# Kernel optimization log

Measured on AMD Instinct MI355X. Metric: run time of the kernel, lower is better.

Reference implementation:

```python
"""Hybrid diffusion / flow-matching backbone: 4 layers of a parallel-head-group trunk.

Inputs:
  x      (BATCH, SEQ, D_MODEL)      noisy latent tokens (flattened grid, GRID_W columns)
  c      (BATCH, D_MODEL)           conditioning vector (timestep + pooled condition)
  ctx    (BATCH, CTX_LEN, D_MODEL)  context tokens (un-noised prefix, no grid / no position)
  c_ctx  (D_MODEL,)                 learned constant modulation vector for context tokens
  plus per-layer parameters stacked along a leading DEPTH axis.
Output:
  latent stream (BATCH, SEQ, D_MODEL)

Each layer: adaLN-modulated sandwich-normed token mixing where one combined input projection
feeds four parallel head groups (Hyena order-2 long convolution, bidirectional S5 diagonal SSM,
multi-scale pooling mixer, grouped-query attention with QK-RMSNorm and 2-D axial rotary),
concatenated into one output projection; then an adaLN-modulated sandwich-normed squared-ReLU MLP.
Context tokens share all weights, are modulated by c_ctx, and only read context tokens.
"""
import math
import jax, jax.numpy as jnp
from jax import lax

D_MODEL = 1024
BATCH = 1
SEQ = 16384
DEPTH = 4

GRID_W = 64
CTX_LEN = 256
EPS = 1e-6
N_MOD = 6
D_MIX = D_MODEL
D_GROUP = D_MIX // 4
HY_WIDTH = D_GROUP
HY_ORDER = 2
HY_SHORT = 3
HY_FREQS = 16
HY_EMB = 1 + 2 * HY_FREQS
HY_FFN = 64
HY_SIN_FREQ = 1.0
HY_DECAY_MIN = 3.07
HY_DECAY_MAX = 15.35
S5_WIDTH = D_GROUP
S5_H = 16
S5_G = S5_WIDTH // S5_H
S5_P = 64
S5_DT_MIN = 0.001
S5_DT_MAX = 0.1
POOL_WIDTH = D_GROUP
POOL_WINDOWS = (2, 4, 8, 16)
POOL_GC = POOL_WIDTH // len(POOL_WINDOWS)
ATT_HEAD_DIM = 64
ATT_Q_HEADS = D_GROUP // ATT_HEAD_DIM
ATT_KV_HEADS = 2
ATT_Q_PER_KV = ATT_Q_HEADS // ATT_KV_HEADS
ATT_SCALE = 1.0 / math.sqrt(ATT_HEAD_DIM)
ROPE_AXIS_DIM = ATT_HEAD_DIM // 2
ROPE_THETA = 10000.0
Q_BLOCK = 128
D_FF = 4 * D_MODEL
IN_COLS = 3 * HY_WIDTH + S5_WIDTH + POOL_WIDTH + ATT_Q_HEADS * ATT_HEAD_DIM + 2 * ATT_KV_HEADS * ATT_HEAD_DIM
SPLIT_IDX = (3 * HY_WIDTH,
             3 * HY_WIDTH + S5_WIDTH,
             3 * HY_WIDTH + S5_WIDTH + POOL_WIDTH,
             3 * HY_WIDTH + S5_WIDTH + POOL_WIDTH + ATT_Q_HEADS * ATT_HEAD_DIM,
             3 * HY_WIDTH + S5_WIDTH + POOL_WIDTH + (ATT_Q_HEADS + ATT_KV_HEADS) * ATT_HEAD_DIM)


def rmsnorm(x, g):
    xf = x.astype(jnp.float32)
    y = xf * lax.rsqrt(jnp.mean(xf * xf, axis=-1, keepdims=True) + EPS)
    return (y * g.astype(jnp.float32)).astype(x.dtype)


def modulate(h, shift, scale):
    return h * (1 + scale) + shift


def short_conv(u, w, b):
    L = u.shape[1]
    pad = HY_SHORT // 2
    up = jnp.pad(u, ((0, 0), (pad, pad), (0, 0)))
    y = b
    for k in range(HY_SHORT):
        y = y + w[k] * up[:, k:k + L]
    return y


def hyena_kernel_spectra(L, w1, b1, w2, b2, w3, decay):
    f32 = jnp.float32
    t = jnp.arange(L, dtype=f32) / L
    freqs = jnp.arange(1, HY_FREQS + 1, dtype=f32)
    ang = 2.0 * math.pi * t[:, None] * freqs[None, :]
    feats = jnp.concatenate([t[:, None], jnp.cos(ang), jnp.sin(ang)], axis=-1)
    h = jnp.sin(HY_SIN_FREQ * (feats @ w1.astype(f32) + b1.astype(f32)))
    h = jnp.sin(HY_SIN_FREQ * (h @ w2.astype(f32) + b2.astype(f32)))
    h = (h @ w3.astype(f32)).reshape(L, HY_ORDER, 2, HY_WIDTH)
    h = h * jnp.exp(-t[:, None, None, None] * jnp.abs(decay.astype(f32))[None])
    h_fwd, h_bwd = h[:, :, 0], h[:, :, 1]
    kern = jnp.concatenate([h_fwd, jnp.zeros((1, HY_ORDER, HY_WIDTH), f32), h_bwd[:L - 1][::-1]], axis=0)
    return jnp.fft.rfft(kern, axis=0)


def fft_long_conv(z, kern_f):
    L = z.shape[1]
    Z = jnp.fft.rfft(z.astype(jnp.float32), n=2 * L, axis=1)
    return jnp.fft.irfft(Z * kern_f[None], n=2 * L, axis=1)[:, :L]


def hyena_mix(u3, conv_w, conv_b, w1, b1, w2, b2, w3, decay, fbias):
    L = u3.shape[1]
    kern_f = hyena_kernel_spectra(L, w1, b1, w2, b2, w3, decay)
    v, x1, x2 = jnp.split(short_conv(u3, conv_w, conv_b), 3, axis=-1)
    z = v.astype(jnp.float32)
    for o, gate in enumerate((x1, x2)):
        z = gate.astype(jnp.float32) * (fft_long_conv(z, kern_f[:, o]) + fbias[o].astype(jnp.float32) * z)
    return z.astype(u3.dtype)


def s5_zoh(a_re, a_im, log_dt, b_re, b_im):
    f32 = jnp.float32
    a_re, a_im = a_re.astype(f32), a_im.astype(f32)
    dt = jnp.exp(log_dt.astype(f32))[:, None]
    mag = jnp.exp(a_re * dt)
    lam_re, lam_im = mag * jnp.cos(a_im * dt), mag * jnp.sin(a_im * dt)
    den = a_re * a_re + a_im * a_im
    nr, ni = lam_re - 1.0, lam_im
    cr = (nr * a_re + ni * a_im) / den
    ci = (ni * a_re - nr * a_im) / den
    b_re, b_im = b_re.astype(f32), b_im.astype(f32)
    bb_re = cr[..., None] * b_re - ci[..., None] * b_im
    bb_im = cr[..., None] * b_im + ci[..., None] * b_re
    return lam_re, lam_im, bb_re, bb_im


def _complex_affine_combine(e1, e2):
    a1r, a1i, b1r, b1i = e1
    a2r, a2i, b2r, b2i = e2
    return (a2r * a1r - a2i * a1i,
            a2r * a1i + a2i * a1r,
            a2r * b1r - a2i * b1i + b2r,
            a2r * b1i + a2i * b1r + b2i)


def diag_scan(lam_re, lam_im, bu_re, bu_im, h0_re, h0_im, reverse):
    if h0_re is not None:
        edge = -1 if reverse else 0
        bu_re = bu_re.at[:, edge].add(lam_re * h0_re - lam_im * h0_im)
        bu_im = bu_im.at[:, edge].add(lam_re * h0_im + lam_im * h0_re)
    a_re = jnp.broadcast_to(lam_re, bu_re.shape)
    a_im = jnp.broadcast_to(lam_im, bu_im.shape)
    _, _, h_re, h_im = lax.associative_scan(_complex_affine_combine, (a_re, a_im, bu_re, bu_im), reverse=reverse, axis=1)
    return h_re, h_im


def s5_readout(h_re, h_im, c_re, c_im):
    B, L = h_re.shape[:2]
    y = jnp.einsum('blgp,ghp->blgh', h_re, c_re.astype(jnp.float32)) - jnp.einsum('blgp,ghp->blgh', h_im, c_im.astype(jnp.float32))
    return y.reshape(B, L, S5_WIDTH)


def s5_glu(y, w, b):
    g = jax.nn.gelu(y)
    return g * jax.nn.sigmoid(g @ w.astype(jnp.float32) + b.astype(jnp.float32))


def s5_mix(u_l, u_c, a_re, a_im, log_dt, b_re, b_im, c_re, c_im, d, glu_w, glu_b, need_ctx_out):
    B, L, _ = u_l.shape
    Lc = u_c.shape[1]
    ul = u_l.astype(jnp.float32)
    uc = u_c.astype(jnp.float32)
    ulg = ul.reshape(B, L, S5_G, S5_H)
    ucg = uc.reshape(B, Lc, S5_G, S5_H)
    dd = d.astype(jnp.float32)
    y_l = dd * ul
    y_c = dd * uc
    for direction in range(2):
        rev = direction == 1
        lam_re, lam_im, bb_re, bb_im = s5_zoh(a_re[direction], a_im[direction], log_dt[direction], b_re[direction], b_im[direction])
        hc_re, hc_im = diag_scan(lam_re, lam_im,
                                 jnp.einsum('blgh,gph->blgp', ucg, bb_re), jnp.einsum('blgh,gph->blgp', ucg, bb_im),
                                 None, None, rev)
        edge = 0 if rev else -1
        hl_re, hl_im = diag_scan(lam_re, lam_im,
                                 jnp.einsum('blgh,gph->blgp', ulg, bb_re), jnp.einsum('blgh,gph->blgp', ulg, bb_im),
                                 hc_re[:, edge], hc_im[:, edge], rev)
        y_l = y_l + s5_readout(hl_re, hl_im, c_re[direction], c_im[direction])
        if need_ctx_out:
            y_c = y_c + s5_readout(hc_re, hc_im, c_re[direction], c_im[direction])
    out_l = s5_glu(y_l, glu_w, glu_b).astype(u_l.dtype)
    out_c = s5_glu(y_c, glu_w, glu_b).astype(u_c.dtype) if need_ctx_out else None
    return out_l, out_c


def pool_mix(u, w, scale):
    B, L, W = u.shape
    uf = u.astype(jnp.float32)
    cs = jnp.concatenate([jnp.zeros((B, 1, W), jnp.float32), jnp.cumsum(uf, axis=1)], axis=1)
    t = jnp.arange(L)
    outs = []
    for g, win in enumerate(POOL_WINDOWS):
        csg = cs[..., g * POOL_GC:(g + 1) * POOL_GC]
        lo = jnp.clip(t - win // 2, 0, L)
        hi = jnp.clip(t + win // 2, 0, L)
        mean = (jnp.take(csg, hi, axis=1) - jnp.take(csg, lo, axis=1)) / (hi - lo).astype(jnp.float32)[None, :, None]
        outs.append(mean - uf[..., g * POOL_GC:(g + 1) * POOL_GC])
    pooled = jnp.stack(outs, axis=2)
    mixed = jnp.einsum('blgc,gcd->blgd', pooled, w.astype(jnp.float32)).reshape(B, L, W)
    return (mixed * scale.astype(jnp.float32)).astype(u.dtype)


def axial_rope_tables(rows, cols):
    inv = ROPE_THETA ** (-jnp.arange(0, ROPE_AXIS_DIM, 2, dtype=jnp.float32) / ROPE_AXIS_DIM)
    ang = jnp.concatenate([rows.astype(jnp.float32)[:, None] * inv[None, :],
                           cols.astype(jnp.float32)[:, None] * inv[None, :]], axis=-1)
    return jnp.cos(ang), jnp.sin(ang)


def apply_rope(x, cos, sin):
    xp = x.astype(jnp.float32).reshape(*x.shape[:-1], ATT_HEAD_DIM // 2, 2)
    x0, x1 = xp[..., 0], xp[..., 1]
    c = cos[None, :, None, :]
    s = sin[None, :, None, :]
    return jnp.stack([x0 * c - x1 * s, x0 * s + x1 * c], axis=-1).reshape(x.shape).astype(x.dtype)


def gqa_softmax(q, k, v):
    s = jnp.einsum('bqkgd,bskd->bkgqs', q, k).astype(jnp.float32) * ATT_SCALE
    p = jax.nn.softmax(s, axis=-1).astype(v.dtype)
    return jnp.einsum('bkgqs,bskd->bqkgd', p, v)


def attention_mix(q_l, k_l, v_l, q_c, k_c, v_c, q_gain, k_gain, rope_cos, rope_sin, need_ctx_out):
    B, L, _ = q_l.shape
    Lc = k_c.shape[1]
    heads = lambda t, h: t.reshape(t.shape[0], t.shape[1], h, ATT_HEAD_DIM)
    ql = apply_rope(rmsnorm(heads(q_l, ATT_Q_HEADS), q_gain), rope_cos, rope_sin)
    kl = apply_rope(rmsnorm(heads(k_l, ATT_KV_HEADS), k_gain), rope_cos, rope_sin)
    kc = rmsnorm(heads(k_c, ATT_KV_HEADS), k_gain)
    vl, vc = heads(v_l, ATT_KV_HEADS), heads(v_c, ATT_KV_HEADS)
    k_all = jnp.concatenate([kl, kc], axis=1)
    v_all = jnp.concatenate([vl, vc], axis=1)
    qb = ql.reshape(B, L // Q_BLOCK, Q_BLOCK, ATT_KV_HEADS, ATT_Q_PER_KV, ATT_HEAD_DIM).transpose(1, 0, 2, 3, 4, 5)
    ob = lax.map(lambda q: gqa_softmax(q, k_all, v_all), qb)
    y_l = ob.transpose(1, 0, 2, 3, 4, 5).reshape(B, L, ATT_Q_HEADS * ATT_HEAD_DIM)
    y_c = None
    if need_ctx_out:
        qc = rmsnorm(heads(q_c, ATT_Q_HEADS), q_gain).reshape(B, Lc, ATT_KV_HEADS, ATT_Q_PER_KV, ATT_HEAD_DIM)
        y_c = gqa_softmax(qc, kc, vc).reshape(B, Lc, ATT_Q_HEADS * ATT_HEAD_DIM)
    return y_l, y_c


def sq_relu_mlp(h, w1, w2):
    return jnp.square(jax.nn.relu(h @ w1)) @ w2


def token_mix_one_stream(a, s5_y, p, att_y, lp):
    y_hy = hyena_mix(a, lp["hy_conv_w"], lp["hy_conv_b"], lp["hy_ffn_w1"], lp["hy_ffn_b1"],
                     lp["hy_ffn_w2"], lp["hy_ffn_b2"], lp["hy_ffn_w3"], lp["hy_decay"], lp["hy_bias"])
    y_pool = pool_mix(p, lp["pool_w"], lp["pool_scale"])
    merged = jnp.concatenate([y_hy.astype(a.dtype), s5_y.astype(a.dtype), y_pool.astype(a.dtype), att_y.astype(a.dtype)], axis=-1)
    return merged @ lp["w_out"]


def layer(xl, xc, c, c_ctx, rope_cos, rope_sin, lp, need_ctx_out):
    mod_l = jnp.split((jax.nn.silu(c) @ lp["mod_w"] + lp["mod_b"])[:, None, :], N_MOD, axis=-1)
    mod_c = jnp.split(jax.nn.silu(c_ctx) @ lp["mod_w"] + lp["mod_b"], N_MOD, axis=-1)
    hl = modulate(rmsnorm(xl, lp["norm_pre_mix"]), mod_l[0], mod_l[1])
    hc = modulate(rmsnorm(xc, lp["norm_pre_mix"]), mod_c[0], mod_c[1])
    a_l, s_l, p_l, q_l, k_l, v_l = jnp.split(hl @ lp["w_in"], SPLIT_IDX, axis=-1)
    a_c, s_c, p_c, q_c, k_c, v_c = jnp.split(hc @ lp["w_in"], SPLIT_IDX, axis=-1)
    y_s5_l, y_s5_c = s5_mix(s_l, s_c, lp["s5_a_re"], lp["s5_a_im"], lp["s5_log_dt"], lp["s5_b_re"], lp["s5_b_im"],
                            lp["s5_c_re"], lp["s5_c_im"], lp["s5_d"], lp["s5_glu_w"], lp["s5_glu_b"], need_ctx_out)
    y_att_l, y_att_c = attention_mix(q_l, k_l, v_l, q_c, k_c, v_c, lp["att_q_norm"], lp["att_k_norm"],
                                     rope_cos, rope_sin, need_ctx_out)
    ol = token_mix_one_stream(a_l, y_s5_l, p_l, y_att_l, lp)
    xl = xl + mod_l[2] * rmsnorm(ol, lp["norm_post_mix"])
    fl = sq_relu_mlp(modulate(rmsnorm(xl, lp["norm_pre_mlp"]), mod_l[3], mod_l[4]), lp["mlp_w1"], lp["mlp_w2"])
    xl = xl + mod_l[5] * rmsnorm(fl, lp["norm_post_mlp"])
    if not need_ctx_out:
        return xl, xc
    oc = token_mix_one_stream(a_c, y_s5_c, p_c, y_att_c, lp)
    xc = xc + mod_c[2] * rmsnorm(oc, lp["norm_post_mix"])
    fc = sq_relu_mlp(modulate(rmsnorm(xc, lp["norm_pre_mlp"]), mod_c[3], mod_c[4]), lp["mlp_w1"], lp["mlp_w2"])
    xc = xc + mod_c[5] * rmsnorm(fc, lp["norm_post_mlp"])
    return xl, xc


def setup_inputs(seed: int = 0) -> dict:
    key = jax.random.key(seed)
    ks = iter(jax.random.split(key, 64))
    f32 = jnp.float32

    def nrm(shape, scale):
        return scale * jax.random.normal(next(ks), shape, f32)

    def gain(shape):
        return 1.0 + nrm(shape, 0.05)

    x = nrm((BATCH, SEQ, D_MODEL), 1.0)
    c = nrm((BATCH, D_MODEL), 1.0)
    ctx = nrm((BATCH, CTX_LEN, D_MODEL), 1.0)
    c_ctx = nrm((D_MODEL,), 1.0)
    mod_w = nrm((DEPTH, D_MODEL, N_MOD * D_MODEL), 0.5 * D_MODEL ** -0.5)
    mod_b = nrm((DEPTH, N_MOD * D_MODEL), 0.02)
    norm_pre_mix = gain((DEPTH, D_MODEL))
    norm_post_mix = gain((DEPTH, D_MODEL))
    norm_pre_mlp = gain((DEPTH, D_MODEL))
    norm_post_mlp = gain((DEPTH, D_MODEL))
    w_in = nrm((DEPTH, D_MODEL, IN_COLS), D_MODEL ** -0.5)
    w_out = nrm((DEPTH, D_MIX, D_MODEL), D_MIX ** -0.5)
    hy_conv_w = nrm((DEPTH, HY_SHORT, 3 * HY_WIDTH), HY_SHORT ** -0.5)
    hy_conv_b = nrm((DEPTH, 3 * HY_WIDTH), 0.02)
    hy_ffn_w1 = nrm((DEPTH, HY_EMB, HY_FFN), HY_EMB ** -0.5)
    hy_ffn_b1 = nrm((DEPTH, HY_FFN), 0.1)
    hy_ffn_w2 = nrm((DEPTH, HY_FFN, HY_FFN), HY_FFN ** -0.5)
    hy_ffn_b2 = nrm((DEPTH, HY_FFN), 0.1)
    hy_ffn_w3 = nrm((DEPTH, HY_FFN, HY_ORDER * 2 * HY_WIDTH), 0.05 * HY_FFN ** -0.5)
    hy_decay = jnp.linspace(HY_DECAY_MIN, HY_DECAY_MAX, HY_WIDTH, dtype=f32)[None, None, None, :] + nrm((DEPTH, HY_ORDER, 2, HY_WIDTH), 0.1)
    hy_bias = nrm((DEPTH, HY_ORDER, HY_WIDTH), 0.1)
    s5_a_re = -0.5 + nrm((DEPTH, 2, S5_G, S5_P), 0.01)
    s5_a_im = math.pi * jnp.arange(S5_P, dtype=f32)[None, None, None, :] + nrm((DEPTH, 2, S5_G, S5_P), 0.01)
    s5_log_dt = math.log(S5_DT_MIN) + jax.random.uniform(next(ks), (DEPTH, 2, S5_G), f32) * (math.log(S5_DT_MAX) - math.log(S5_DT_MIN))
    s5_b_re = nrm((DEPTH, 2, S5_G, S5_P, S5_H), (2 * S5_H) ** -0.5)
    s5_b_im = nrm((DEPTH, 2, S5_G, S5_P, S5_H), (2 * S5_H) ** -0.5)
    s5_c_re = nrm((DEPTH, 2, S5_G, S5_H, S5_P), (2 * S5_P) ** -0.5)
    s5_c_im = nrm((DEPTH, 2, S5_G, S5_H, S5_P), (2 * S5_P) ** -0.5)
    s5_d = nrm((DEPTH, S5_WIDTH), 0.5)
    s5_glu_w = nrm((DEPTH, S5_WIDTH, S5_WIDTH), S5_WIDTH ** -0.5)
    s5_glu_b = nrm((DEPTH, S5_WIDTH), 0.02)
    pool_w = nrm((DEPTH, len(POOL_WINDOWS), POOL_GC, POOL_GC), POOL_GC ** -0.5)
    pool_scale = 1.0 + nrm((DEPTH, POOL_WIDTH), 0.1)
    att_q_norm = gain((DEPTH, ATT_HEAD_DIM))
    att_k_norm = gain((DEPTH, ATT_HEAD_DIM))
    mlp_w1 = nrm((DEPTH, D_MODEL, D_FF), D_MODEL ** -0.5)
    mlp_w2 = nrm((DEPTH, D_FF, D_MODEL), D_FF ** -0.5)
    return {"x": x, "c": c, "ctx": ctx, "c_ctx": c_ctx, "mod_w": mod_w, "mod_b": mod_b,
            "norm_pre_mix": norm_pre_mix, "norm_post_mix": norm_post_mix,
            "norm_pre_mlp": norm_pre_mlp, "norm_post_mlp": norm_post_mlp,
            "w_in": w_in, "w_out": w_out, "hy_conv_w": hy_conv_w, "hy_conv_b": hy_conv_b,
            "hy_ffn_w1": hy_ffn_w1, "hy_ffn_b1": hy_ffn_b1, "hy_ffn_w2": hy_ffn_w2, "hy_ffn_b2": hy_ffn_b2,
            "hy_ffn_w3": hy_ffn_w3, "hy_decay": hy_decay, "hy_bias": hy_bias,
            "s5_a_re": s5_a_re, "s5_a_im": s5_a_im, "s5_log_dt": s5_log_dt,
            "s5_b_re": s5_b_re, "s5_b_im": s5_b_im, "s5_c_re": s5_c_re, "s5_c_im": s5_c_im,
            "s5_d": s5_d, "s5_glu_w": s5_glu_w, "s5_glu_b": s5_glu_b,
            "pool_w": pool_w, "pool_scale": pool_scale, "att_q_norm": att_q_norm, "att_k_norm": att_k_norm,
            "mlp_w1": mlp_w1, "mlp_w2": mlp_w2}


def reference(x, c, ctx, c_ctx, mod_w, mod_b, norm_pre_mix, norm_post_mix, norm_pre_mlp, norm_post_mlp,
              w_in, w_out, hy_conv_w, hy_conv_b, hy_ffn_w1, hy_ffn_b1, hy_ffn_w2, hy_ffn_b2, hy_ffn_w3,
              hy_decay, hy_bias, s5_a_re, s5_a_im, s5_log_dt, s5_b_re, s5_b_im, s5_c_re, s5_c_im, s5_d,
              s5_glu_w, s5_glu_b, pool_w, pool_scale, att_q_norm, att_k_norm, mlp_w1, mlp_w2):
    L = x.shape[1]
    ROWS = L // GRID_W
    rows = jnp.repeat(jnp.arange(ROWS, dtype=jnp.int32), GRID_W)
    cols = jnp.tile(jnp.arange(GRID_W, dtype=jnp.int32), ROWS)
    rope_cos, rope_sin = axial_rope_tables(rows, cols)
    xl, xc = x, ctx
    for i in range(DEPTH):
        lp = {"mod_w": mod_w[i], "mod_b": mod_b[i],
              "norm_pre_mix": norm_pre_mix[i], "norm_post_mix": norm_post_mix[i],
              "norm_pre_mlp": norm_pre_mlp[i], "norm_post_mlp": norm_post_mlp[i],
              "w_in": w_in[i], "w_out": w_out[i], "hy_conv_w": hy_conv_w[i], "hy_conv_b": hy_conv_b[i],
              "hy_ffn_w1": hy_ffn_w1[i], "hy_ffn_b1": hy_ffn_b1[i], "hy_ffn_w2": hy_ffn_w2[i],
              "hy_ffn_b2": hy_ffn_b2[i], "hy_ffn_w3": hy_ffn_w3[i], "hy_decay": hy_decay[i], "hy_bias": hy_bias[i],
              "s5_a_re": s5_a_re[i], "s5_a_im": s5_a_im[i], "s5_log_dt": s5_log_dt[i],
              "s5_b_re": s5_b_re[i], "s5_b_im": s5_b_im[i], "s5_c_re": s5_c_re[i], "s5_c_im": s5_c_im[i],
              "s5_d": s5_d[i], "s5_glu_w": s5_glu_w[i], "s5_glu_b": s5_glu_b[i],
              "pool_w": pool_w[i], "pool_scale": pool_scale[i],
              "att_q_norm": att_q_norm[i], "att_k_norm": att_k_norm[i],
              "mlp_w1": mlp_w1[i], "mlp_w2": mlp_w2[i]}
        xl, xc = layer(xl, xc, c, c_ctx, rope_cos, rope_sin, lp, i < DEPTH - 1)
    return xl
```

## Files before the change

### kernel.hip

```cpp
#include <hip/hip_runtime.h>
#include <hip/hip_cooperative_groups.h>
#include <cstdio>
#include <cstdint>
namespace cg = cooperative_groups;

__device__ __forceinline__ int lndv(int i) { asm volatile("" : "+v"(i)); return i; }
__device__ __forceinline__ int lnds(int i) { asm volatile("" : "+v"(i)); return __builtin_amdgcn_readfirstlane(i); }
__device__ __forceinline__ int tid_of(int wave_s) { int z = 0; asm volatile("" : "+v"(z)); return (wave_s << 6) + (int)__builtin_amdgcn_mbcnt_hi(~0u, __builtin_amdgcn_mbcnt_lo(~0u, (unsigned)z)); }
namespace pg8 {
#define PG8_LAS __attribute__((address_space(3)))
typedef unsigned short bf16_t;
typedef short bf16x8 __attribute__((ext_vector_type(8)));
typedef float f32x4 __attribute__((ext_vector_type(4)));
typedef unsigned u32x4 __attribute__((ext_vector_type(4)));
constexpr int BM = 256, BK = 64, HALF = 128, HTB = HALF * BK * 2  , STAGE_BYTES = 8 * HTB, NXCD = 8, WGM = 8;

__host__ __device__ __forceinline__ int lds_byte(int r, int c) { const int st = (r >> 4) * 2 + (c >> 5), rr = r & 15, cc = c & 31, ob = rr * 64 + cc * 2; return st * 1024 + (ob ^ (((ob >> 9) & 1) << 5)); }
__host__ __device__ __forceinline__ void stage_rc(int b, int& R, int& C) { const int st = b / 1024, sb = b % 1024, swz = sb ^ (((sb >> 9) & 1) << 5); R = (st >> 1) * 16 + swz / 64; C = (st & 1) * 32 + (swz % 64) / 2; }
__host__ __device__ __forceinline__ int perm32(int rho) { const int n = rho >> 4, i = rho & 15; return 8 * (i >> 2) + 4 * n + (i & 3); }

struct Unit { int pm, pn; };
struct Gemm { const bf16_t* A; const bf16_t* Bt; int M, N, K, tid; };

struct StaticOrder {
    int nM, nN, nwg, G, c;
    __host__ __device__ void init(int M, int N, int G_, int c_) { nM = M / BM; nN = N / BM; nwg = nM * nN; G = G_; c = c_; }
    __host__ __device__ bool next(int i, Unit& u) const {
        const long L = (long)i * G + c; if (L >= nwg) return false;
        int wgid = (int)L; { const int q = nwg / NXCD, r = nwg % NXCD, xcd = wgid % NXCD, off = wgid / NXCD; wgid = (xcd < r ? xcd * (q + 1) : r * (q + 1) + (xcd - r) * q) + off; }
        const int nig = WGM * nN, gid = wgid / nig, fm = gid * WGM, gsz = (nM - fm) < WGM ? (nM - fm) : WGM;
        u.pm = fm + ((wgid % nig) % gsz); u.pn = (wgid % nig) / gsz; return true;
    }
    __device__ __forceinline__ void a_ready(const Unit&) const {}
    __device__ __forceinline__ void done(const Unit&) const {}
};

__device__ __forceinline__ unsigned cvt_pk_bf16(float lo, float hi) { unsigned r; asm volatile("v_cvt_pk_bf16_f32 %0, %1, %2" : "=v"(r) : "v"(lo), "v"(hi)); return r; }

template <int ACT> struct EpiBf16 {
    static constexpr bool PERM = true, AFTER_DRAIN = false;
    bf16_t* O; int ldc;
    __device__ __forceinline__ void operator()(const f32x4 (&acc)[2][2][4][2], const Unit& u, int wr, int wc, int fr, int fq) const {
        const int row0 = u.pm * BM + wr * 64 + fr, col0 = u.pn * BM + wc * 32 + 8 * fq;
#pragma unroll
        for (int ai = 0; ai < 2; ++ai)
#pragma unroll
            for (int m = 0; m < 4; ++m) { bf16_t* rowp = O + (size_t)(row0 + ai * HALF + m * 16) * ldc + col0;
#pragma unroll
                for (int bj = 0; bj < 2; ++bj) { f32x4 v0 = acc[ai][bj][m][0], v1 = acc[ai][bj][m][1];
                    if (ACT == 1) {
#pragma unroll
                        for (int e = 0; e < 4; ++e) { float a = v0[e] > 0.f ? v0[e] : 0.f; v0[e] = a * a; float b = v1[e] > 0.f ? v1[e] : 0.f; v1[e] = b * b; } }
                    u32x4 w; w.x = cvt_pk_bf16(v0[0], v0[1]); w.y = cvt_pk_bf16(v0[2], v0[3]); w.z = cvt_pk_bf16(v1[0], v1[1]); w.w = cvt_pk_bf16(v1[2], v1[3]);
                    *(u32x4*)(rowp + bj * HALF) = w; } }
    }
};
struct EpiSumsq {
    static constexpr bool PERM = true, AFTER_DRAIN = false;
    bf16_t* O; int ldc; float* ss;
    __device__ __forceinline__ void operator()(const f32x4 (&acc)[2][2][4][2], const Unit& u, int wr, int wc, int fr, int fq) const {
        const int row0 = u.pm * BM + wr * 64 + fr, col0 = u.pn * BM + wc * 32 + 8 * fq;
#pragma unroll
        for (int ai = 0; ai < 2; ++ai)
#pragma unroll
            for (int m = 0; m < 4; ++m) { const int row = row0 + ai * HALF + m * 16; bf16_t* rowp = O + (size_t)row * ldc + col0; float s = 0.f;
#pragma unroll
                for (int bj = 0; bj < 2; ++bj) { const f32x4 v0 = acc[ai][bj][m][0], v1 = acc[ai][bj][m][1];
                    s += (v0[0] * v0[0] + v0[1] * v0[1]) + (v0[2] * v0[2] + v0[3] * v0[3]) + (v1[0] * v1[0] + v1[1] * v1[1]) + (v1[2] * v1[2] + v1[3] * v1[3]);
                    u32x4 w; w.x = cvt_pk_bf16(v0[0], v0[1]); w.y = cvt_pk_bf16(v0[2], v0[3]); w.z = cvt_pk_bf16(v1[0], v1[1]); w.w = cvt_pk_bf16(v1[2], v1[3]);
                    *(u32x4*)(rowp + bj * HALF) = w; }
                s += __shfl_xor(s, 16); s += __shfl_xor(s, 32);
                if (fq == 0) atomicAdd(ss + row, s); }
    }
};
struct EpiFilt {
    static constexpr bool PERM = false, AFTER_DRAIN = false;
    float* F; const float* decay;
    __device__ __forceinline__ void operator()(const f32x4 (&acc)[2][2][4][2], const Unit& u, int wr, int wc, int fr, int fq) const {
        const int row0 = u.pm * BM + wr * 64 + fr, col0 = u.pn * BM + wc * 32 + 4 * fq;
#pragma unroll
        for (int bj = 0; bj < 2; ++bj)
#pragma unroll
            for (int n = 0; n < 2; ++n) {
                const int cb = col0 + bj * HALF + n * 16;
                const f32x4 dc = *(const f32x4*)(decay + cb);
#pragma unroll
                for (int e = 0; e < 4; ++e) { const int col = cb + e; const float ad = __builtin_fabsf(dc[e]);
                    float* fp = F + (size_t)((((col & 255) * 2 + (col >> 9)) * 2) + ((col >> 8) & 1)) * 16384;
#pragma unroll
                    for (int ai = 0; ai < 2; ++ai)
#pragma unroll
                        for (int m = 0; m < 4; ++m) { const int r = row0 + ai * HALF + m * 16; const float t = (float)r * (1.0f / 16384.0f);
                            fp[r] = acc[ai][bj][m][n][e] * expf(-t * ad); } } }
    }
};

template <class Epi, class Sched, bool ALIGN_EPI = false, bool SP2 = false>
__device__ __forceinline__ void gemm_phase(PG8_LAS unsigned char* lds, const Gemm g, const Sched& S, const Epi& E) {
    const int tid = g.tid, wid = __builtin_amdgcn_readfirstlane(tid >> 6), lane = tid & 63, wr = wid >> 2, wc = wid & 3, fr = lane & 15, fq = lane >> 4;
    const int K = g.K, nt = K / BK;
    unsigned voffA[2], voffB[2];
#pragma unroll
    for (int i = 0; i < 2; ++i) { int R, C; stage_rc(tid * 16 + i * 8192, R, C); const int Rb = Epi::PERM ? ((R & ~31) + perm32(R & 31)) : R;
        voffA[i] = (unsigned)(R * K + C) * 2u; voffB[i] = (unsigned)(Rb * K + C) * 2u; }
    const size_t kstep = (size_t)(BK * 2);
    const size_t hstep = (size_t)HALF * K * 2;
    const size_t tstep = 2 * hstep;
    const unsigned ldsw = (unsigned)wid * 1024u;
    const int aoff = lds_byte(wr * 64 + fr, fq * 8), boff = lds_byte(wc * 32 + fr, fq * 8);
#define PG8_SA(b, h) (((b) * 2 + (h)) * HTB)
#define PG8_SB(b, h) ((4 + (b) * 2 + (h)) * HTB)
#define PG8_STAGE(bufoff, gbase, voff) do { _Pragma("unroll") for (int _i = 0; _i < 2; ++_i) \
        __builtin_amdgcn_global_load_lds((const unsigned*)((const char*)(gbase) + (voff)[_i]), (PG8_LAS unsigned*)(lds + (bufoff) + ldsw + _i * 8192), 16, 0, 0); } while (0)
#define PG8_LDA(dst, b, h) do { _Pragma("unroll") for (int m = 0; m < 4; ++m) _Pragma("unroll") for (int k = 0; k < 2; ++k) dst[m][k] = *(const PG8_LAS bf16x8*)(lds + PG8_SA(b, h) + aoff + m * 2048 + k * 1024); } while (0)
#define PG8_LDB(dst, b, h) do { _Pragma("unroll") for (int n = 0; n < 2; ++n) _Pragma("unroll") for (int k = 0; k < 2; ++k) dst[n][k] = *(const PG8_LAS bf16x8*)(lds + PG8_SB(b, h) + boff + n * 2048 + k * 1024); } while (0)
#define PG8_MMA(ai, bj, At, Bt) do { __builtin_amdgcn_s_setprio(1); _Pragma("unroll") for (int m = 0; m < 4; ++m) _Pragma("unroll") for (int n = 0; n < 2; ++n) _Pragma("unroll") for (int k = 0; k < 2; ++k) \
        acc[ai][bj][m][n] = __builtin_amdgcn_mfma_f32_16x16x32_bf16(Bt[n][k], At[m][k], acc[ai][bj][m][n], 0, 0, 0); __builtin_amdgcn_s_setprio(0); } while (0)
#define PG8_WAIT_V(n) asm volatile("s_waitcnt vmcnt(" #n ")" ::: "memory")
#define PG8_WAIT_L(n) asm volatile("s_waitcnt lgkmcnt(" #n ")" ::: "memory")
#define PG8_BAR __builtin_amdgcn_s_barrier()
#define PG8_SCHED __builtin_amdgcn_sched_barrier(0)
    Unit cur, nxt; int ui = 0;
    if (!S.next(0, cur)) return;
    f32x4 acc[2][2][4][2];
#pragma unroll
    for (int a = 0; a < 2; ++a)
#pragma unroll
        for (int b = 0; b < 2; ++b)
#pragma unroll
            for (int m = 0; m < 4; ++m)
#pragma unroll
                for (int n = 0; n < 2; ++n) acc[a][b][m][n] = (f32x4){0.f, 0.f, 0.f, 0.f};
    bf16x8 At[4][2], B0[2][2], B1[2][2];
    const char* cA = (const char*)g.A + (size_t)cur.pm * tstep; const char* cB = (const char*)g.Bt + (size_t)cur.pn * tstep;
    S.a_ready(cur);
    if constexpr (SP2) {
        PG8_STAGE(PG8_SB(0, 0), cB, voffB); PG8_STAGE(PG8_SB(0, 1), cB + hstep, voffB); PG8_STAGE(PG8_SA(0, 0), cA, voffA); PG8_STAGE(PG8_SA(0, 1), cA + hstep, voffA);
        if (wr == 1) PG8_BAR;
        PG8_WAIT_V(2); PG8_BAR;
        PG8_STAGE(PG8_SB(1, 0), cB + kstep, voffB); PG8_STAGE(PG8_SA(1, 0), cA + kstep, voffA); PG8_STAGE(PG8_SB(1, 1), cB + hstep + kstep, voffB);
        PG8_WAIT_V(6); PG8_BAR;
    } else {
        PG8_STAGE(PG8_SB(0, 0), cB, voffB); PG8_STAGE(PG8_SA(0, 0), cA, voffA); PG8_STAGE(PG8_SB(0, 1), cB + hstep, voffB); PG8_STAGE(PG8_SA(0, 1), cA + hstep, voffA);
        if (wr == 1) PG8_BAR;
        PG8_WAIT_V(4); PG8_BAR;
        PG8_STAGE(PG8_SB(1, 0), cB + kstep, voffB); PG8_STAGE(PG8_SA(1, 0), cA + kstep, voffA); PG8_STAGE(PG8_SB(1, 1), cB + hstep + kstep, voffB);
        PG8_WAIT_V(6); PG8_BAR;
    }
    for (;;) {
        const bool has_next = S.next(ui + 1, nxt);
        const char* nA = has_next ? (const char*)g.A + (size_t)nxt.pm * tstep : cA; const char* nB = has_next ? (const char*)g.Bt + (size_t)nxt.pn * tstep : cB;
        for (int t = 0; t < nt; t += 2) {
            const bool last = (t == nt - 2);
            const char* a1 = cA + (size_t)(t + 1) * kstep;
            const char* a2 = last ? nA : cA + (size_t)(t + 2) * kstep; const char* b2 = last ? nB : cB + (size_t)(t + 2) * kstep;
            const char* a3 = a2 + kstep; const char* b3 = b2 + kstep;
            if (last && has_next) S.a_ready(nxt);
            if constexpr (SP2) {
            PG8_LDB(B0, 0, 0); PG8_LDB(B1, 0, 1); PG8_SCHED; PG8_LDA(At, 0, 0); PG8_STAGE(PG8_SA(1, 1), a1 + hstep, voffA);
            PG8_WAIT_V(8); PG8_WAIT_L(0); PG8_BAR; PG8_MMA(0, 0, At, B0); PG8_MMA(0, 1, At, B1); PG8_BAR; PG8_SCHED;
            PG8_LDA(At, 0, 1); PG8_STAGE(PG8_SB(0, 0), b2, voffB); PG8_STAGE(PG8_SB(0, 1), b2 + hstep, voffB); PG8_STAGE(PG8_SA(0, 0), a2, voffA);
            PG8_WAIT_V(8); PG8_WAIT_L(0); PG8_BAR; PG8_MMA(1, 0, At, B0); PG8_MMA(1, 1, At, B1); PG8_BAR; PG8_SCHED;
            PG8_LDB(B0, 1, 0); PG8_LDB(B1, 1, 1); PG8_SCHED; PG8_LDA(At, 1, 0); PG8_STAGE(PG8_SA(0, 1), a2 + hstep, voffA);
            PG8_WAIT_V(8); PG8_WAIT_L(0); PG8_BAR; PG8_MMA(0, 0, At, B0); PG8_MMA(0, 1, At, B1); PG8_BAR; PG8_SCHED;
            PG8_LDA(At, 1, 1); PG8_STAGE(PG8_SB(1, 0), b3, voffB); PG8_STAGE(PG8_SB(1, 1), b3 + hstep, voffB); PG8_STAGE(PG8_SA(1, 0), a3, voffA);
            PG8_WAIT_V(8); PG8_WAIT_L(0); PG8_BAR; PG8_MMA(1, 0, At, B0); PG8_MMA(1, 1, At, B1); PG8_BAR; PG8_SCHED;
            } else {
            PG8_LDB(B0, 0, 0); PG8_SCHED; PG8_LDA(At, 0, 0); PG8_STAGE(PG8_SA(1, 1), a1 + hstep, voffA);
            PG8_WAIT_L(8); PG8_BAR; PG8_WAIT_L(0); PG8_MMA(0, 0, At, B0); PG8_BAR; PG8_SCHED;
            PG8_LDB(B1, 0, 1); PG8_STAGE(PG8_SB(0, 0), b2, voffB);
            PG8_BAR; PG8_WAIT_L(0); PG8_MMA(0, 1, At, B1); PG8_BAR;
            PG8_LDA(At, 0, 1); PG8_STAGE(PG8_SA(0, 0), a2, voffA);
            PG8_BAR; PG8_WAIT_L(0); PG8_MMA(1, 0, At, B0); PG8_BAR; PG8_SCHED;
            PG8_STAGE(PG8_SB(0, 1), b2 + hstep, voffB);
            PG8_WAIT_V(6); PG8_BAR; PG8_MMA(1, 1, At, B1); PG8_BAR;
            PG8_LDB(B0, 1, 0); PG8_SCHED; PG8_LDA(At, 1, 0); PG8_STAGE(PG8_SA(0, 1), a2 + hstep, voffA);
            PG8_WAIT_L(8); PG8_BAR; PG8_WAIT_L(0); PG8_MMA(0, 0, At, B0); PG8_BAR; PG8_SCHED;
            PG8_LDB(B1, 1, 1); PG8_STAGE(PG8_SB(1, 0), b3, voffB);
            PG8_BAR; PG8_WAIT_L(0); PG8_MMA(0, 1, At, B1); PG8_BAR;
            PG8_LDA(At, 1, 1); PG8_STAGE(PG8_SA(1, 0), a3, voffA);
            PG8_BAR; PG8_WAIT_L(0); PG8_MMA(1, 0, At, B0); PG8_BAR; PG8_SCHED;
            PG8_STAGE(PG8_SB(1, 1), b3 + hstep, voffB);
            PG8_WAIT_V(6); PG8_BAR; PG8_MMA(1, 1, At, B1); PG8_BAR;
            }
        }
        if constexpr (ALIGN_EPI) { if (wr == 0) PG8_BAR; }
        if constexpr (!Epi::AFTER_DRAIN) { E(acc, cur, wr, wc, fr, fq); S.done(cur); }
        if (!has_next) break;
#pragma unroll
        for (int a = 0; a < 2; ++a)
#pragma unroll
            for (int b = 0; b < 2; ++b)
#pragma unroll
                for (int m = 0; m < 4; ++m)
#pragma unroll
                    for (int n = 0; n < 2; ++n) acc[a][b][m][n] = (f32x4){0.f, 0.f, 0.f, 0.f};
        cur = nxt; cA = nA; cB = nB; ++ui;
        if constexpr (ALIGN_EPI) { if (wr == 1) PG8_BAR; }
    }
    PG8_WAIT_V(0);
    if constexpr (!ALIGN_EPI) { if (wr == 0) PG8_BAR; }
    PG8_BAR;
    if constexpr (Epi::AFTER_DRAIN) { E.fused(acc, cur, wr, wc, fr, fq, lds, wid, lane); S.done(cur); }
#undef PG8_SA
#undef PG8_SB
#undef PG8_STAGE
#undef PG8_LDA
#undef PG8_LDB
#undef PG8_MMA
#undef PG8_WAIT_V
#undef PG8_WAIT_L
#undef PG8_BAR
#undef PG8_SCHED
}
}
#define LAS __attribute__((address_space(3)))
typedef unsigned short bf16_t;
typedef short bf16x8 __attribute__((ext_vector_type(8)));
typedef float f32x4 __attribute__((ext_vector_type(4)));
typedef float f32x2 __attribute__((ext_vector_type(2)));
typedef float f32x16 __attribute__((ext_vector_type(16)));
typedef unsigned u32x4 __attribute__((ext_vector_type(4)));
typedef unsigned u32x2 __attribute__((ext_vector_type(2)));

constexpr int LCTX = 256, LSEQ = 16384, R = LCTX + LSEQ;
constexpr int DM = 1024, NIN = 1792, FF = 4096, NLAYER = 4;
constexpr int NFFT = 16384;
constexpr int NCH = R / 16;
constexpr float EPS = 1e-6f;
constexpr float QSCALE = 0.125f * 1.4426950408889634f;
constexpr size_t KiB = 1024, MiB = 1024 * 1024;
constexpr size_t WS_SS1 = 0, WS_SS2 = 128 * KiB, WS_MODV = 256 * KiB, WS_TW = 512 * KiB, WS_LAMT = 640 * KiB, WS_H2C = 704 * KiB;
constexpr size_t WS_BAR = 768 * KiB;
constexpr size_t WS_XC = 1 * MiB;
constexpr size_t WS_WIN = 2 * MiB, WS_WOUT = 6 * MiB, WS_W1 = 8 * MiB, WS_W2 = 16 * MiB, WS_W3T = 24 * MiB, WS_GLUT = 24 * MiB + 512 * KiB;
constexpr size_t WS_S5M = 25 * MiB;
constexpr size_t WS_KCT = 33 * MiB;
constexpr size_t WS_H2L = 34 * MiB;
constexpr size_t WS_H = 38 * MiB;
constexpr size_t WS_VXT = 38 * MiB, WS_Z2T = 62 * MiB;
constexpr size_t WS_OL = 71 * MiB;
constexpr size_t WS_SC = 71 * MiB, WS_HIN = WS_SC + (size_t)32 * NCH * 128 * 4;
constexpr size_t WS_U = 104 * MiB, WS_MERGED = 161 * MiB, WS_QN = 194 * MiB, WS_GBUF = WS_QN, WS_KN = 203 * MiB, WS_FILT = 208 * MiB, WS_Z1 = 272 * MiB;
constexpr size_t WS_HID = 104 * MiB;
constexpr size_t WS_ROPE = 288 * MiB;
constexpr size_t WS_END = 292 * MiB;
constexpr int LDS_BYTES = 138 * 1024, XB_LDS_OFF = 137 * 1024;

struct P { const float* in[37]; float* out; unsigned char* ws; int lo, hi; };
__device__ __forceinline__ int lnd(int i) { asm volatile("" : "+v"(i)); return __builtin_amdgcn_readfirstlane(i); }
#define PIN(i) (p.in[lnd(i)])
__device__ __forceinline__ unsigned char* lndp(unsigned char* q) { unsigned lo = (unsigned)(uintptr_t)q, hi = (unsigned)((uintptr_t)q >> 32); asm volatile("" : "+v"(lo), "+v"(hi)); lo = __builtin_amdgcn_readfirstlane(lo); hi = __builtin_amdgcn_readfirstlane(hi); return (unsigned char*)(((uintptr_t)hi << 32) | (uintptr_t)lo); }


__device__ __forceinline__ unsigned f2bf(float f) { unsigned u = __builtin_bit_cast(unsigned, f); return (u + 0x7fffu + ((u >> 16) & 1u)) >> 16; }
__device__ __forceinline__ unsigned pk2(float lo, float hi) { return f2bf(lo) | (f2bf(hi) << 16); }
__device__ __forceinline__ float bflo(unsigned w) { return __builtin_bit_cast(float, w << 16); }
__device__ __forceinline__ float bfhi(unsigned w) { return __builtin_bit_cast(float, w & 0xffff0000u); }
__device__ __forceinline__ float bf1(bf16_t b) { return __builtin_bit_cast(float, (unsigned)b << 16); }
__device__ __forceinline__ float wave_sum(float v) {
#pragma unroll
    for (int o = 1; o < 64; o <<= 1) v += __shfl_xor(v, o);
    return v;
}
__device__ __forceinline__ f32x2 cmul(f32x2 a, f32x2 b) { return (f32x2){a.x * b.x - a.y * b.y, a.x * b.y + a.y * b.x}; }
__device__ __forceinline__ f32x2 cmulc(f32x2 a, f32x2 b) { return (f32x2){a.x * b.x + a.y * b.y, a.y * b.x - a.x * b.y}; }
__device__ __forceinline__ f32x2 cconj(f32x2 a) { return (f32x2){a.x, -a.y}; }

__device__ __forceinline__ void pro_mod(const int wave_s_, const P& p, LAS unsigned char* lds) { unsigned char* const wsb = lndp(p.ws); const int tidx_ = tid_of(wave_s_); const int bidx_ = lnds((int)blockIdx.x);
    const float* c = PIN(1); const float* cc = PIN(3); const float* mw = PIN(4); const float* mb = PIN(5);
    float* modv = (float*)(wsb + WS_MODV);
    LAS float* red = (LAS float*)lds;
    const int tid = tidx_, cq = tid & 15, ks = tid >> 4;
    for (int item = bidx_; item < 4 * 96; item += gridDim.x) {
        const int layer = item / 96, n0 = (item % 96) * 64;
        f32x4 aL = {0.f, 0.f, 0.f, 0.f}, aC = {0.f, 0.f, 0.f, 0.f};
        const float* wp = mw + ((size_t)layer * 1024 + ks * 32) * 6144 + n0 + 4 * cq;
        for (int k = 0; k < 32; ++k) {
            const float cv = c[ks * 32 + k], xv = cc[ks * 32 + k];
            const float sl = cv / (1.f + expf(-cv)), sc = xv / (1.f + expf(-xv));
            const f32x4 w = *(const f32x4*)(wp + (size_t)k * 6144);
            aL += w * sl; aC += w * sc;
        }
        LAS float* r = red + (ks * 16 + cq) * 8;
        r[0] = aL[0]; r[1] = aL[1]; r[2] = aL[2]; r[3] = aL[3]; r[4] = aC[0]; r[5] = aC[1]; r[6] = aC[2]; r[7] = aC[3];
        __syncthreads();
        if (tid < 128) { const int cq2 = tid & 15, j = tid >> 4; float s = 0.f;
            for (int k2 = 0; k2 < 32; ++k2) s += red[(k2 * 16 + cq2) * 8 + j];
            const int n = n0 + 4 * cq2 + (j & 3), stream = j >> 2;
            modv[(layer * 2 + stream) * 6144 + n] = s + mb[layer * 6144 + n]; }
        __syncthreads();
    }
}
__device__ __forceinline__ void pro_tables(const int wave_s_, const P& p) { unsigned char* const wsb = lndp(p.ws); const int tidx_ = tid_of(wave_s_); const int bidx_ = lnds((int)blockIdx.x);
    const int gt = bidx_ * 512 + tidx_, GT = gridDim.x * 512;
    f32x2* tw = (f32x2*)(wsb + WS_TW);
    for (int t = gt; t <= 8192; t += GT) { float s, c; sincospif((float)t * (1.0f / 8192.0f), &s, &c); tw[t] = (f32x2){c, -s}; }
    f32x2* rope = (f32x2*)(wsb + WS_ROPE);
    for (int i = gt; i < LSEQ * 32; i += GT) { const int t = i >> 5, j = i & 31; const int pos = j < 16 ? (t >> 6) : (t & 63);
        const float inv = powf(10000.0f, -(float)(2 * (j & 15)) / 32.0f); const float ang = (float)pos * inv; float s, c; sincosf(ang, &s, &c); rope[i] = (f32x2){c, s}; }
}
__device__ __forceinline__ void ew_phase(const int wave_s_, const P& p, int mode, int layer) { unsigned char* const wsb = lndp(p.ws); const int tidx_ = tid_of(wave_s_); const int bidx_ = lnds((int)blockIdx.x);
    const int lane = tidx_ & 63, wave = tidx_ >> 6;
    const int gw = bidx_ * 8 + wave, NGW = gridDim.x * 8;
    const float* modv = (const float*)(wsb + WS_MODV);
    const float* ss = (const float*)(wsb + (mode == 1 ? WS_SS1 : WS_SS2));
    const bf16_t* OL = (const bf16_t*)(wsb + WS_OL);
    bf16_t* H = (bf16_t*)(wsb + WS_H);
    float* xc = (float*)(wsb + WS_XC);
    const float* gpost = (mode == 1 ? PIN(7) : PIN(9)) + layer * 1024;
    const int gi = mode == 1 ? 2 : 5;
    const bool donorm = !(mode == 2 && layer == NLAYER - 1);
    const int nl = mode == 2 ? layer + 1 : layer;
    const float* gpre = (mode == 1 ? PIN(8) : PIN(6)) + (donorm ? nl : 0) * 1024;
    const int shi = mode == 1 ? 3 : 0, sci = mode == 1 ? 4 : 1;
    for (int row = gw; row < R; row += NGW) {
        const int stream = row < LCTX ? 1 : 0;
        float* xp = row < LCTX ? xc + (size_t)row * 1024 : p.out + (size_t)(row - LCTX) * 1024;
        const float* src = mode == 0 ? (row < LCTX ? PIN(2) + (size_t)row * 1024 : PIN(0) + (size_t)(row - LCTX) * 1024) : xp;
        f32x4 v[4];
#pragma unroll
        for (int j = 0; j < 4; ++j) v[j] = *(const f32x4*)(src + j * 256 + lane * 4);
        if (mode != 0) {
            const float rs = rsqrtf(ss[row] * (1.0f / 1024.0f) + EPS);
            const float* mg = modv + (layer * 2 + stream) * 6144 + gi * 1024;
#pragma unroll
            for (int j = 0; j < 4; ++j) { const int col = j * 256 + lane * 4;
                const f32x4 g = *(const f32x4*)(mg + col) * *(const f32x4*)(gpost + col) * rs;
                const u32x2 o = *(const u32x2*)(OL + (size_t)row * 1024 + col);
                v[j] += g * (f32x4){bflo(o.x), bfhi(o.x), bflo(o.y), bfhi(o.y)}; }
        }
#pragma unroll
        for (int j = 0; j < 4; ++j) *(f32x4*)(xp + j * 256 + lane * 4) = v[j];
        if (donorm) {
            float s = 0.f;
#pragma unroll
            for (int j = 0; j < 4; ++j) s += (v[j][0] * v[j][0] + v[j][1] * v[j][1]) + (v[j][2] * v[j][2] + v[j][3] * v[j][3]);
            s = wave_sum(s);
            const float rstd = rsqrtf(s * (1.0f / 1024.0f) + EPS);
            const float* msh = modv + (nl * 2 + stream) * 6144 + shi * 1024; const float* msc = modv + (nl * 2 + stream) * 6144 + sci * 1024;
#pragma unroll
            for (int j = 0; j < 4; ++j) { const int col = j * 256 + lane * 4;
                const f32x4 y = v[j] * rstd * *(const f32x4*)(gpre + col) * (*(const f32x4*)(msc + col) + 1.0f) + *(const f32x4*)(msh + col);
                u32x2 w; w.x = pk2(y[0], y[1]); w.y = pk2(y[2], y[3]);
                *(u32x2*)(H + (size_t)row * 1024 + col) = w; }
        }
    }
}
__device__ __forceinline__ void transpose_item(const float* W, int K, int N, bf16_t* WT, int ldo, LAS float* scr, int item, int lane) {
    const int nblk = N / 32, kb = item / nblk, nb = item % nblk, k0 = 64 * kb, n0 = 32 * nb;
#pragma unroll 8
    for (int i = 0; i < 32; ++i) { const int kk = 2 * i + (lane >> 5); scr[kk * 33 + (lane & 31)] = W[(size_t)(k0 + kk) * N + n0 + (lane & 31)]; }
    asm volatile("s_waitcnt lgkmcnt(0)" ::: "memory");
    const int c = lane & 7;
#pragma unroll
    for (int j = 0; j < 4; ++j) { const int n = (lane >> 3) + 8 * j; const LAS float* s = scr + (8 * c) * 33 + n;
        u32x4 o; o.x = pk2(s[0 * 33], s[1 * 33]); o.y = pk2(s[2 * 33], s[3 * 33]); o.z = pk2(s[4 * 33], s[5 * 33]); o.w = pk2(s[6 * 33], s[7 * 33]);
        *(u32x4*)(WT + (size_t)(n0 + n) * ldo + k0 + 8 * c) = o; }
    asm volatile("s_waitcnt lgkmcnt(0)" ::: "memory");
}
__device__ __forceinline__ void prep_layer(const int wave_s_, const P& p, int l, LAS unsigned char* lds) { unsigned char* const wsb = lndp(p.ws); const int tidx_ = tid_of(wave_s_); const int bidx_ = lnds((int)blockIdx.x);
    const int tid = tidx_, lane = tid & 63, wave = tid >> 6;
    const int gt = bidx_ * 512 + tid, GT = gridDim.x * 512;
    bf16_t* WIN = (bf16_t*)(wsb + WS_WIN); bf16_t* WOUT = (bf16_t*)(wsb + WS_WOUT); bf16_t* W1 = (bf16_t*)(wsb + WS_W1); bf16_t* W2 = (bf16_t*)(wsb + WS_W2);
    bf16_t* W3T = (bf16_t*)(wsb + WS_W3T); bf16_t* GLUT = (bf16_t*)(wsb + WS_GLUT); bf16_t* H2L = (bf16_t*)(wsb + WS_H2L); float* H2C = (float*)(wsb + WS_H2C);
    {
        const u32x4 z4 = {0u, 0u, 0u, 0u};
        for (int i = gt; i < 1024 * 8; i += GT) *(u32x4*)(W3T + (size_t)(i >> 3) * 128 + 64 + (i & 7) * 8) = z4;
        for (int i = gt; i < 16384 * 8; i += GT) *(u32x4*)(H2L + (size_t)(i >> 3) * 128 + 64 + (i & 7) * 8) = z4;
    }
    constexpr int I_IN = 16 * 56, I_OUT = 16 * 32, I_1 = 16 * 128, I_2 = 64 * 32, I_3 = 1 * 32, I_G = 4 * 8;
    constexpr int NTILE = I_IN + I_OUT + I_1 + I_2 + I_3 + I_G;
    constexpr int N_S5 = 32, N_H2 = 130, N_TR = (NTILE + 7) / 8, N_ITEMS = N_S5 + N_H2 + N_TR;
    for (int item = bidx_; item < N_ITEMS; item += gridDim.x) {
        __syncthreads();
        if (item < N_S5) {
            LAS f32x2* pw = (LAS f32x2*)lds;
            LAS f32x2* bb = pw + 17 * 64;
            LAS f32x2* cc = bb + 64 * 16;
            LAS f32x2* crci = cc + 16 * 64;
            LAS float* kt = (LAS float*)(crci + 64);
            float* lamT = (float*)(wsb + WS_LAMT);
            const int dg = item, dir = dg >> 4, g = dg & 15; const int pb = ((l * 2 + dir) * 16 + g);
            if (tid < 64) {
                const float are = PIN(21)[pb * 64 + tid], aim = PIN(22)[pb * 64 + tid]; const float dt = expf(PIN(23)[pb]);
                const float mag = expf(are * dt), ang = aim * dt; const float lr = mag * cosf(ang), li = mag * sinf(ang);
                const float den = are * are + aim * aim, nr = lr - 1.0f, ni = li;
                crci[tid] = (f32x2){(nr * are + ni * aim) / den, (ni * are - nr * aim) / den};
                f32x2 w = {1.f, 0.f}; const f32x2 lam = {lr, li};
                for (int k = 0; k <= 16; ++k) { pw[k * 64 + tid] = w; w = cmul(w, lam); }
                const f32x2 l16 = pw[16 * 64 + tid]; lamT[dg * 128 + tid] = l16.x; lamT[dg * 128 + 64 + tid] = l16.y;
            }
            __syncthreads();
            for (int idx = tid; idx < 1024; idx += 512) {
                { const int pp = idx >> 4, h = idx & 15; const float bre = PIN(24)[(size_t)(pb * 64 + pp) * 16 + h], bim = PIN(25)[(size_t)(pb * 64 + pp) * 16 + h]; const f32x2 cr = crci[pp];
                  bb[idx] = (f32x2){cr.x * bre - cr.y * bim, cr.x * bim + cr.y * bre}; }
                { cc[idx] = (f32x2){PIN(26)[(size_t)pb * 1024 + idx], PIN(27)[(size_t)pb * 1024 + idx]}; }
            }
            __syncthreads();
            for (int idx = tid; idx < 4096; idx += 512) { const int k = idx >> 8, hp = (idx >> 4) & 15, h = idx & 15; float s = 0.f;
                for (int pp = 0; pp < 64; ++pp) { const f32x2 t = cmul(cc[hp * 64 + pp], pw[k * 64 + pp]); const f32x2 b = bb[pp * 16 + h]; s += t.x * b.x - t.y * b.y; }
                kt[idx] = s; }
            __syncthreads();
            unsigned* KI = (unsigned*)(wsb + WS_S5M + (size_t)dg * 256 * KiB); unsigned* BB = KI + 32768; unsigned* CC = BB + 16384;
            const float* dsk = PIN(28) + l * 256 + g * 16;
            for (int i2 = tid; i2 < 32768; i2 += 512) { const int n = i2 >> 7, kp = i2 & 127, kk = 2 * kp, s = kk >> 4, h = kk & 15, t = n >> 4, hp = n & 15;
                const int lag = dir == 0 ? t - s : s - t; float v0 = 0.f, v1 = 0.f;
                if (lag >= 0) { v0 = kt[(lag * 16 + hp) * 16 + h]; v1 = kt[(lag * 16 + hp) * 16 + h + 1]; }
                if (dir == 0 && lag == 0) { if (h == hp) v0 += dsk[hp]; if (h + 1 == hp) v1 += dsk[hp]; }
                KI[i2] = pk2(v0, v1); }
            for (int i2 = tid; i2 < 16384; i2 += 512) { const int col = i2 >> 7, kp = i2 & 127, kk = 2 * kp, s = kk >> 4, h = kk & 15, ri = col >> 6, pp = col & 63;
                const int e = dir == 0 ? 15 - s : s; const f32x2 w = pw[e * 64 + pp]; const f32x2 a = cmul(w, bb[pp * 16 + h]), b = cmul(w, bb[pp * 16 + h + 1]);
                BB[i2] = ri == 0 ? pk2(a.x, b.x) : pk2(a.y, b.y); }
            for (int i2 = tid; i2 < 16384; i2 += 512) { const int n = i2 >> 6, cp = i2 & 63, col = 2 * cp, ri = col >> 6, pp = col & 63, t = n >> 4, hp = n & 15;
                const int e = dir == 0 ? t + 1 : 16 - t; const f32x2 a = cmul(cc[hp * 64 + pp], pw[e * 64 + pp]), b = cmul(cc[hp * 64 + pp + 1], pw[e * 64 + pp + 1]);
                CC[i2] = ri == 0 ? pk2(a.x, b.x) : pk2(-a.y, -b.y); }
        } else if (item < N_S5 + N_H2) {
            LAS float* w1s = (LAS float*)lds; LAS float* b1s = w1s + 33 * 64; LAS float* w2s = b1s + 64; LAS float* b2s = w2s + 4096;
            for (int i = tid; i < 33 * 64; i += 512) w1s[i] = PIN(14)[l * 33 * 64 + i];
            for (int i = tid; i < 4096; i += 512) w2s[i] = PIN(16)[l * 4096 + i];
            if (tid < 64) { b1s[tid] = PIN(15)[l * 64 + tid]; b2s[tid] = PIN(17)[l * 64 + tid]; }
            __syncthreads();
            const int rr = (item - N_S5) * 128 + (tid >> 2), part = tid & 3; const bool isctx = rr >= LSEQ; const int n = isctx ? rr - LSEQ : rr;
            const float t = (float)n / (isctx ? 256.0f : 16384.0f);
            float h1[64];
#pragma unroll
            for (int j = 0; j < 64; ++j) h1[j] = b1s[j] + t * w1s[j];
            _Pragma("nounroll") for (int f = 1; f <= 16; ++f) { float cs, sn; sincospif(2.0f * t * (float)f, &sn, &cs);
#pragma unroll
                for (int j = 0; j < 64; ++j) h1[j] += cs * w1s[f * 64 + j] + sn * w1s[(16 + f) * 64 + j]; }
#pragma unroll
            for (int j = 0; j < 64; ++j) h1[j] = sinpif(h1[j] * 0.3183098861837907f);
            _Pragma("nounroll") for (int jj = 0; jj < 16; jj += 2) { const int j = part * 16 + jj; float a0 = b2s[j], a1 = b2s[j + 1];
#pragma unroll
                for (int i = 0; i < 64; ++i) { a0 += h1[i] * w2s[i * 64 + j]; a1 += h1[i] * w2s[i * 64 + j + 1]; }
                a0 = sinpif(a0 * 0.3183098861837907f); a1 = sinpif(a1 * 0.3183098861837907f);
                if (isctx) { H2C[n * 64 + j] = a0; H2C[n * 64 + j + 1] = a1; } else *(unsigned*)(H2L + (size_t)n * 128 + j) = pk2(a0, a1); }
        } else {
            LAS float* scr = (LAS float*)(lds + wave * 16384);
            int r = (item - N_S5 - N_H2) * 8 + wave;
            if (r < NTILE) {
                if (r < I_IN) transpose_item(PIN(10) + (size_t)l * DM * NIN, DM, NIN, WIN, DM, scr, r, lane);
                else if ((r -= I_IN) < I_OUT) transpose_item(PIN(11) + (size_t)l * DM * DM, DM, DM, WOUT, DM, scr, r, lane);
                else if ((r -= I_OUT) < I_1) transpose_item(PIN(35) + (size_t)l * DM * FF, DM, FF, W1, DM, scr, r, lane);
                else if ((r -= I_1) < I_2) transpose_item(PIN(36) + (size_t)l * FF * DM, FF, DM, W2, FF, scr, r, lane);
                else if ((r -= I_2) < I_3) transpose_item(PIN(18) + (size_t)l * 64 * 1024, 64, 1024, W3T, 128, scr, r, lane);
                else { r -= I_3; transpose_item(PIN(29) + (size_t)l * 256 * 256, 256, 256, GLUT, 256, scr, r, lane); }
            }
        }
    }
    __syncthreads();
}

template <int EPI> __device__ __forceinline__ void ctx_gemm16(const bf16_t* A, int lda, const bf16_t* Bt, int N, int K, bf16_t* O, int ldo, float* ss, const bf16_t* aux, const float* bias, int gw, int NGW, int lane) {
    const int m = lane & 15, kq = lane >> 4; const int ntile = 16 * (N >> 4);
    for (int it = gw; it < ntile; it += NGW) {
        const int rt = it & 15, ctile = it >> 4;
        f32x4 acc = {0.f, 0.f, 0.f, 0.f};
        const bf16_t* ap = A + (size_t)(rt * 16 + m) * lda + 8 * kq; const bf16_t* bp = Bt + (size_t)(ctile * 16 + m) * K + 8 * kq;
#pragma unroll 8
        for (int ks = 0; ks < (K >> 5); ++ks) { const bf16x8 a = *(const bf16x8*)(ap + ks * 32); const bf16x8 b = *(const bf16x8*)(bp + ks * 32); acc = __builtin_amdgcn_mfma_f32_16x16x32_bf16(a, b, acc, 0, 0, 0); }
        const int col = ctile * 16 + m;
#pragma unroll
        for (int i = 0; i < 4; ++i) { const int row = rt * 16 + 4 * kq + i; float v = acc[i];
            if (EPI == 0) { float s = v * v; s += __shfl_xor(s, 1); s += __shfl_xor(s, 2); s += __shfl_xor(s, 4); s += __shfl_xor(s, 8); if (m == 0) atomicAdd(ss + row, s); }
            if (EPI == 1) { v = v > 0.f ? v * v : 0.f; }
            if (EPI == 2) { const float gv = bf1(aux[(size_t)row * 256 + col]); v = gv / (1.0f + expf(-(v + bias[col]))); }
            O[(size_t)row * ldo + col] = (bf16_t)f2bf(v); }
    }
}
__device__ __forceinline__ void pb_attprep(const int wave_s_, const P& p, int l) { unsigned char* const wsb = lndp(p.ws); const int tidx_ = tid_of(wave_s_); const int bidx_ = lnds((int)blockIdx.x);
    const int gt = bidx_ * 512 + tidx_, GT = gridDim.x * 512;
    const bf16_t* U = (const bf16_t*)(wsb + WS_U); bf16_t* QN = (bf16_t*)(wsb + WS_QN); bf16_t* KN = (bf16_t*)(wsb + WS_KN);
    const f32x2* rope = (const f32x2*)(wsb + WS_ROPE);
    for (int idx = gt; idx < R * 6; idx += GT) {
        const int row = idx / 6, slot = idx - row * 6;
        const bf16_t* src = U + (size_t)row * NIN + (slot < 4 ? 1280 + slot * 64 : 1536 + (slot - 4) * 64);
        const float* gain = (slot < 4 ? PIN(33) : PIN(34)) + l * 64;
        float x[64]; float ms = 0.f;
#pragma unroll
        for (int c = 0; c < 8; ++c) { const u32x4 w = *(const u32x4*)(src + c * 8);
            x[c * 8 + 0] = bflo(w.x); x[c * 8 + 1] = bfhi(w.x); x[c * 8 + 2] = bflo(w.y); x[c * 8 + 3] = bfhi(w.y); x[c * 8 + 4] = bflo(w.z); x[c * 8 + 5] = bfhi(w.z); x[c * 8 + 6] = bflo(w.w); x[c * 8 + 7] = bfhi(w.w); }
#pragma unroll
        for (int d = 0; d < 64; ++d) ms += x[d] * x[d];
        const float rs = rsqrtf(ms * (1.0f / 64.0f) + EPS);
#pragma unroll
        for (int d = 0; d < 64; ++d) x[d] = x[d] * rs * gain[d];
        if (row >= LCTX) { const f32x2* rp = rope + (size_t)(row - LCTX) * 32;
#pragma unroll
            for (int i = 0; i < 32; ++i) { const f32x2 cs = rp[i]; const float x0 = x[2 * i], x1 = x[2 * i + 1]; x[2 * i] = x0 * cs.x - x1 * cs.y; x[2 * i + 1] = x0 * cs.y + x1 * cs.x; } }
        const float sc = slot < 4 ? QSCALE : 1.0f;
        bf16_t* dst = slot < 4 ? QN + (size_t)row * 256 + slot * 64 : KN + (size_t)row * 128 + (slot - 4) * 64;
#pragma unroll
        for (int c = 0; c < 8; ++c) { u32x4 w; w.x = pk2(x[c * 8] * sc, x[c * 8 + 1] * sc); w.y = pk2(x[c * 8 + 2] * sc, x[c * 8 + 3] * sc); w.z = pk2(x[c * 8 + 4] * sc, x[c * 8 + 5] * sc); w.w = pk2(x[c * 8 + 6] * sc, x[c * 8 + 7] * sc);
            *(u32x4*)(dst + c * 8) = w; }
    }
}
template <int NT> __device__ __forceinline__ void s5local_item(unsigned char* wsb, int dg, int ct, int n0, int lane) {
    const bf16_t* U = (const bf16_t*)(wsb + WS_U); float* SC = (float*)(wsb + WS_SC);
    const int m = lane & 15, kq = lane >> 4, g = dg & 15;
    const bf16_t* BB = (const bf16_t*)(wsb + WS_S5M + (size_t)dg * 256 * KiB + 128 * KiB) + (size_t)n0 * 16 * 256;
    f32x4 acc[NT];
#pragma unroll
    for (int n = 0; n < NT; ++n) acc[n] = (f32x4){0.f, 0.f, 0.f, 0.f};
    const int chunk = ct * 16 + m;
#pragma unroll 2
    for (int ks = 0; ks < 8; ++ks) {
        const int k0 = ks * 32 + 8 * kq;
        const bf16x8 a = *(const bf16x8*)(U + (size_t)(chunk * 16 + (k0 >> 4)) * NIN + 768 + g * 16 + (k0 & 15));
#pragma unroll
        for (int n = 0; n < NT; ++n) { const bf16x8 b = *(const bf16x8*)(BB + (size_t)(n * 16 + m) * 256 + k0);
            acc[n] = __builtin_amdgcn_mfma_f32_16x16x32_bf16(a, b, acc[n], 0, 0, 0); }
    }
#pragma unroll
    for (int n = 0; n < NT; ++n)
#pragma unroll
        for (int i = 0; i < 4; ++i) SC[((size_t)dg * NCH + ct * 16 + 4 * kq + i) * 128 + (n0 + n) * 16 + m] = acc[n][i];
}
__device__ __forceinline__ void pb_s5local(const int wave_s_, const P& p) { unsigned char* const wsb = lndp(p.ws); const int tidx_ = tid_of(wave_s_); const int bidx_ = lnds((int)blockIdx.x);
    const int lane = tidx_ & 63, wave = tidx_ >> 6, gw = bidx_ * 8 + wave, NGW = gridDim.x * 8;
    for (int it = gw; it < 32 * 64; it += NGW) s5local_item<8>(wsb, it >> 6, 1 + (it & 63), 0, lane);
    if (wave == 0) for (int it = bidx_; it < 32 * 8; it += gridDim.x) s5local_item<1>(wsb, it >> 3, 0, it & 7, lane);
}
__device__ __forceinline__ void pb_pool(const int wave_s_, const P& p, int l, LAS unsigned char* lds) { unsigned char* const wsb = lndp(p.ws); const int tidx_ = tid_of(wave_s_); const int bidx_ = lnds((int)blockIdx.x);
    const int tid = tidx_;
    const bf16_t* U = (const bf16_t*)(wsb + WS_U); bf16_t* MG = (bf16_t*)(wsb + WS_MERGED);
    LAS float* ut = (LAS float*)lds;
    LAS float* pt = ut + 80 * 64;
    LAS float* wt = pt + 64 * 65;
    for (int item = bidx_; item < 260 * 4; item += gridDim.x) {
        const int g = item & 3, r0 = (item >> 2) * 64; const int win = 2 << g, hw = win >> 1;
        const int seg0 = r0 < LCTX ? 0 : LCTX, seg1 = r0 < LCTX ? LCTX : R;
        __syncthreads();
        for (int i = tid; i < 80 * 8; i += 512) { const int rr = i >> 3, c8 = (i & 7) * 8; const int row = r0 - 8 + rr; f32x4 a = {0.f, 0.f, 0.f, 0.f}, b = a;
            if (row >= seg0 && row < seg1) { const u32x4 w = *(const u32x4*)(U + (size_t)row * NIN + 1024 + g * 64 + c8); a = (f32x4){bflo(w.x), bfhi(w.x), bflo(w.y), bfhi(w.y)}; b = (f32x4){bflo(w.z), bfhi(w.z), bflo(w.w), bfhi(w.w)}; }
            *(LAS f32x4*)(ut + rr * 64 + c8) = a; *(LAS f32x4*)(ut + rr * 64 + c8 + 4) = b; }
        for (int i = tid; i < 4096; i += 512) wt[i] = PIN(31)[(size_t)(l * 4 + g) * 4096 + i];
        __syncthreads();
        { const int t = tid >> 3, c8 = (tid & 7) * 8; const int row = r0 + t;
          int lo = row - hw; if (lo < seg0) lo = seg0; int hi = row + hw; if (hi > seg1) hi = seg1; const float inv = 1.0f / (float)(hi - lo);
#pragma unroll
          for (int c = 0; c < 8; ++c) { float s = 0.f; for (int rr = lo; rr < hi; ++rr) s += ut[(rr - r0 + 8) * 64 + c8 + c]; pt[t * 65 + c8 + c] = s * inv - ut[(t + 8) * 64 + c8 + c]; } }
        __syncthreads();
        { const int t = tid >> 3, d8 = (tid & 7) * 8; float acc[8];
#pragma unroll
          for (int d = 0; d < 8; ++d) acc[d] = 0.f;
          for (int c = 0; c < 64; ++c) { const float pv = pt[t * 65 + c]; const f32x4 w0 = *(const LAS f32x4*)(wt + c * 64 + d8), w1 = *(const LAS f32x4*)(wt + c * 64 + d8 + 4);
              acc[0] += pv * w0[0]; acc[1] += pv * w0[1]; acc[2] += pv * w0[2]; acc[3] += pv * w0[3]; acc[4] += pv * w1[0]; acc[5] += pv * w1[1]; acc[6] += pv * w1[2]; acc[7] += pv * w1[3]; }
          const float* sc = PIN(32) + l * 256 + g * 64 + d8;
          u32x4 w; w.x = pk2(acc[0] * sc[0], acc[1] * sc[1]); w.y = pk2(acc[2] * sc[2], acc[3] * sc[3]); w.z = pk2(acc[4] * sc[4], acc[5] * sc[5]); w.w = pk2(acc[6] * sc[6], acc[7] * sc[7]);
          *(u32x4*)(MG + (size_t)(r0 + t) * 1024 + 512 + g * 64 + d8) = w; }
    }
    __syncthreads();
}
__device__ __forceinline__ void pb_shortconv(const int wave_s_, const P& p, int l, LAS unsigned char* lds) { unsigned char* const wsb = lndp(p.ws); const int tidx_ = tid_of(wave_s_); const int bidx_ = lnds((int)blockIdx.x);
    const int tid = tidx_;
    const bf16_t* U = (const bf16_t*)(wsb + WS_U); bf16_t* VXT = (bf16_t*)(wsb + WS_VXT);
    LAS float* ut = (LAS float*)lds;
    const float* cw = PIN(12) + (size_t)l * 3 * 768; const float* cb = PIN(13) + l * 768;
    for (int item = bidx_; item < 256 * 12; item += gridDim.x) {
        const int cbk = item % 12, t0 = (item / 12) * 64, c0 = cbk * 64;
        __syncthreads();
        for (int i = tid; i < 66 * 8; i += 512) { const int rr = i >> 3, c8 = (i & 7) * 8; const int t = t0 - 1 + rr; f32x4 a = {0.f, 0.f, 0.f, 0.f}, b = a;
            if (t >= 0 && t < LSEQ) { const u32x4 w = *(const u32x4*)(U + (size_t)(LCTX + t) * NIN + c0 + c8); a = (f32x4){bflo(w.x), bfhi(w.x), bflo(w.y), bfhi(w.y)}; b = (f32x4){bflo(w.z), bfhi(w.z), bflo(w.w), bfhi(w.w)}; }
            LAS float* d = ut + rr * 65 + c8; d[0] = a[0]; d[1] = a[1]; d[2] = a[2]; d[3] = a[3]; d[4] = b[0]; d[5] = b[1]; d[6] = b[2]; d[7] = b[3]; }
        __syncthreads();
        { const int c = tid >> 3, t8 = (tid & 7) * 8; const int col = c0 + c; const float w0 = cw[col], w1 = cw[768 + col], w2 = cw[1536 + col], b = cb[col]; float y[8];
#pragma unroll
          for (int i = 0; i < 8; ++i) y[i] = b + w0 * ut[(t8 + i) * 65 + c] + w1 * ut[(t8 + i + 1) * 65 + c] + w2 * ut[(t8 + i + 2) * 65 + c];
          u32x4 w; w.x = pk2(y[0], y[1]); w.y = pk2(y[2], y[3]); w.z = pk2(y[4], y[5]); w.w = pk2(y[6], y[7]);
          *(u32x4*)(VXT + (size_t)col * LSEQ + t0 + t8) = w; }
    }
    __syncthreads();
}
__device__ __forceinline__ void pa_ctxtaps(const int wave_s_, const P& p, int l) { unsigned char* const wsb = lndp(p.ws); const int tidx_ = tid_of(wave_s_); const int bidx_ = lnds((int)blockIdx.x);
    const float* H2C = (const float*)(wsb + WS_H2C); float* KCT = (float*)(wsb + WS_KCT);
    const float* w3 = PIN(18) + (size_t)l * 64 * 1024; const float* dec = PIN(19) + l * 1024;
    for (int idx = bidx_ * 512 + tidx_; idx < 2 * 256 * 256; idx += gridDim.x * 512) {
        const int ch = idx & 255, n = (idx >> 8) & 255, o = idx >> 16;
        float af = 0.f, ab = 0.f;
#pragma unroll 8
        for (int j = 0; j < 64; ++j) { const float hv = H2C[n * 64 + j]; af += hv * w3[j * 1024 + o * 512 + ch]; ab += hv * w3[j * 1024 + o * 512 + 256 + ch]; }
        const float t = (float)n * (1.0f / 256.0f);
        float* kc = KCT + (size_t)(o * 256 + ch) * 512;
        kc[255 + n] = af * expf(-t * __builtin_fabsf(dec[o * 512 + ch])); if (n < 255) kc[254 - n] = ab * expf(-t * __builtin_fabsf(dec[o * 512 + 256 + ch])); else kc[511] = 0.f;
    }
}
__device__ __forceinline__ void pb_ctxhyena(const int wave_s_, const P& p, int l, LAS unsigned char* lds) { unsigned char* const wsb = lndp(p.ws); const int tidx_ = tid_of(wave_s_); const int bidx_ = lnds((int)blockIdx.x);
    const int tid = tidx_;
    const bf16_t* U = (const bf16_t*)(wsb + WS_U); bf16_t* MG = (bf16_t*)(wsb + WS_MERGED); const float* KCT = (const float*)(wsb + WS_KCT);
    LAS float* zc = (LAS float*)lds; LAS float* x1c = zc + 256; LAS float* x2c = zc + 512; LAS float* kc = zc + 768; LAS float* part = zc + 1280;
    const float* cw = PIN(12) + (size_t)l * 3 * 768; const float* cb = PIN(13) + l * 768;
    for (int ch = bidx_; ch < 256; ch += gridDim.x) {
        __syncthreads();
        if (tid < 256) { const int t = tid;
#pragma unroll
            for (int s = 0; s < 3; ++s) { const int col = s * 256 + ch; const float w0 = cw[col], w1 = cw[768 + col], w2 = cw[1536 + col], b = cb[col];
                const float um = t > 0 ? bf1(U[(size_t)(t - 1) * NIN + col]) : 0.f, u0 = bf1(U[(size_t)t * NIN + col]), up = t < 255 ? bf1(U[(size_t)(t + 1) * NIN + col]) : 0.f;
                (s == 0 ? zc : s == 1 ? x1c : x2c)[t] = b + w0 * um + w1 * u0 + w2 * up; } }
        for (int o = 0; o < 2; ++o) {
            kc[tid] = KCT[(size_t)(o * 256 + ch) * 512 + tid];
            __syncthreads();
            const int t = tid & 255, s0 = (tid >> 8) * 128; float y = 0.f;
#pragma unroll 8
            for (int s = 0; s < 128; ++s) y += zc[s0 + s] * kc[255 + t - s0 - s];
            part[tid] = y;
            __syncthreads();
            float zn = 0.f;
            if (tid < 256) zn = (o == 0 ? x1c[t] : x2c[t]) * (part[t] + part[256 + t] + PIN(20)[(l * 2 + o) * 256 + ch] * zc[t]);
            __syncthreads();
            if (tid < 256) zc[t] = zn;
            __syncthreads();
        }
        if (tid < 256) MG[(size_t)tid * 1024 + ch] = (bf16_t)f2bf(zc[tid]);
    }
    __syncthreads();
}

__device__ __forceinline__ void pc_s5carry(const int wave_s_, const P& p, LAS unsigned char* lds) { unsigned char* const wsb = lndp(p.ws); const int tidx_ = tid_of(wave_s_); const int bidx_ = lnds((int)blockIdx.x);
    const float* SC = (const float*)(wsb + WS_SC); float* HIN = (float*)(wsb + WS_HIN); const float* lamT = (const float*)(wsb + WS_LAMT);
    LAS f32x2* ex = (LAS f32x2*)lds;
    const int pl = tidx_ & 31, seg = tidx_ >> 5;
    for (int wb = bidx_; wb < 64; wb += gridDim.x) {
        const int chain = wb * 32 + pl, dg = chain >> 6, pp = chain & 63, dir = dg >> 4;
        const f32x2 lam = {lamT[dg * 128 + pp], lamT[dg * 128 + 64 + pp]};
        const float* sb = SC + (size_t)dg * NCH * 128 + pp; float* hb = HIN + (size_t)dg * NCH * 128 + pp;
        f32x2 h = {0.f, 0.f};
        for (int b0 = 0; b0 < 65; b0 += 13) {
            f32x2 sv[13];
#pragma unroll
            for (int j = 0; j < 13; ++j) { const int q = seg * 65 + b0 + j; const int c = dir == 0 ? q : (q < 16 ? 15 - q : NCH + 15 - q); sv[j] = (f32x2){sb[(size_t)c * 128], sb[(size_t)c * 128 + 64]}; }
#pragma unroll
            for (int j = 0; j < 13; ++j) h = cmul(lam, h) + sv[j];
        }
        __syncthreads();
        ex[seg * 32 + pl] = h;
        __syncthreads();
        f32x2 l65 = {1.f, 0.f};
        for (int k = 0; k < 65; ++k) l65 = cmul(l65, lam);
        f32x2 cin = {0.f, 0.f};
        for (int s2 = 0; s2 < seg; ++s2) cin = cmul(l65, cin) + ex[s2 * 32 + pl];
        h = cin;
        for (int b0 = 0; b0 < 65; b0 += 13) {
            f32x2 sv[13]; int cidx[13];
#pragma unroll
            for (int j = 0; j < 13; ++j) { const int q = seg * 65 + b0 + j; const int c = dir == 0 ? q : (q < 16 ? 15 - q : NCH + 15 - q); cidx[j] = c; sv[j] = (f32x2){sb[(size_t)c * 128], sb[(size_t)c * 128 + 64]}; }
#pragma unroll
            for (int j = 0; j < 13; ++j) { hb[(size_t)cidx[j] * 128] = h.x; hb[(size_t)cidx[j] * 128 + 64] = h.y; h = cmul(lam, h) + sv[j]; }
        }
    }
    __syncthreads();
}
typedef __bf16 bf16x2_t __attribute__((ext_vector_type(2)));
__device__ __forceinline__ unsigned cvtpk(float lo, float hi) { f32x2 v = {lo, hi}; bf16x2_t b = __builtin_convertvector(v, bf16x2_t); return __builtin_bit_cast(unsigned, b); }
constexpr float ATT_THR = 10.0f;
__device__ __forceinline__ void pc_attention(const int wave_s_, const P& p, LAS unsigned char* lds) { unsigned char* const wsb = lndp(p.ws); const int tidx_ = tid_of(wave_s_); const int bidx_ = lnds((int)blockIdx.x);
    const int tid = tidx_, lane = tid & 63, wave = tid >> 6, r32 = lane & 31, hi = lane >> 5;
    const bf16_t* U = (const bf16_t*)(wsb + WS_U); const bf16_t* QN = (const bf16_t*)(wsb + WS_QN); const bf16_t* KN = (const bf16_t*)(wsb + WS_KN); bf16_t* MG = (bf16_t*)(wsb + WS_MERGED);
    constexpr int RS = 72;
    LAS bf16_t* Ks = (LAS bf16_t*)lds;
    LAS bf16_t* Vs = Ks + 2 * 64 * RS;
    for (int unit = bidx_; unit < 260; unit += gridDim.x) {
        int kh, qb; if (unit < 256) { kh = unit & 1; qb = 2 + (unit >> 1); } else { kh = unit & 1; qb = (unit - 256) >> 1; }
        const int nt = qb < 2 ? 4 : 260;
        const int hq = kh * 2 + (wave >> 2); const int qrow = qb * 128 + (wave & 3) * 32 + r32;
        bf16x8 qr[4];
#pragma unroll
        for (int dk = 0; dk < 4; ++dk) qr[dk] = *(const bf16x8*)(QN + (size_t)qrow * 256 + hq * 64 + dk * 16 + hi * 8);
        f32x16 o0, o1, negm;
#pragma unroll
        for (int i = 0; i < 16; ++i) { o0[i] = 0.f; o1[i] = 0.f; negm[i] = 0.f; }
        float mref = 0.f, lsum = 0.f;
        const int klr = tid >> 3, kseg = (tid & 7) * 8;
        const int vlr = lane, vseg = wave * 8;
        const bf16_t* kg = KN + (size_t)klr * 128 + kh * 64 + kseg; const bf16_t* vg = U + (size_t)vlr * NIN + 1664 + kh * 64 + vseg;
        u32x4 kreg = *(const u32x4*)kg, vreg = *(const u32x4*)vg;
        __syncthreads();
        for (int t = 0; t < nt; ++t) {
            const int buf = t & 1;
            LAS bf16_t* Kb = Ks + buf * 64 * RS; LAS bf16_t* Vb = Vs + buf * 64 * RS;
            *(LAS u32x4*)(Kb + klr * RS + kseg) = kreg;
            { LAS bf16_t* vd = Vb + vseg * RS + vlr;
              vd[0 * RS] = (bf16_t)(vreg.x & 0xffffu); vd[1 * RS] = (bf16_t)(vreg.x >> 16); vd[2 * RS] = (bf16_t)(vreg.y & 0xffffu); vd[3 * RS] = (bf16_t)(vreg.y >> 16);
              vd[4 * RS] = (bf16_t)(vreg.z & 0xffffu); vd[5 * RS] = (bf16_t)(vreg.z >> 16); vd[6 * RS] = (bf16_t)(vreg.w & 0xffffu); vd[7 * RS] = (bf16_t)(vreg.w >> 16); }
            if (t + 1 < nt) { kreg = *(const u32x4*)(kg + (size_t)(t + 1) * 64 * 128); vreg = *(const u32x4*)(vg + (size_t)(t + 1) * 64 * NIN); }
            __syncthreads();
            f32x16 p0, p1;
            __builtin_amdgcn_s_setprio(1);
#pragma unroll
            for (int dk = 0; dk < 4; ++dk) {
                const bf16x8 a0 = *(const LAS bf16x8*)(Kb + r32 * RS + dk * 16 + hi * 8);
                const bf16x8 a1 = *(const LAS bf16x8*)(Kb + (32 + r32) * RS + dk * 16 + hi * 8);
                if (dk == 0) { p0 = __builtin_amdgcn_mfma_f32_32x32x16_bf16(a0, qr[0], negm, 0, 0, 0); p1 = __builtin_amdgcn_mfma_f32_32x32x16_bf16(a1, qr[0], negm, 0, 0, 0); }
                else { p0 = __builtin_amdgcn_mfma_f32_32x32x16_bf16(a0, qr[dk], p0, 0, 0, 0); p1 = __builtin_amdgcn_mfma_f32_32x32x16_bf16(a1, qr[dk], p1, 0, 0, 0); }
            }
            __builtin_amdgcn_s_setprio(0);
            float mx = fmaxf(fmaxf(p0[0], p0[1]), p1[0]);
#pragma unroll
            for (int i = 2; i < 16; i += 2) mx = fmaxf(fmaxf(mx, p0[i]), p0[i + 1]);
#pragma unroll
            for (int i = 1; i < 15; i += 2) mx = fmaxf(fmaxf(mx, p1[i]), p1[i + 1]);
            mx = fmaxf(mx, p1[15]);
            mx = fmaxf(mx, __shfl_xor(mx, 32));
            const bool first = (t == 0);
            if (first || __any(mx > ATT_THR)) {
                const float d = first ? mx : fmaxf(mx, 0.f);
                mref += d;
#pragma unroll
                for (int i = 0; i < 16; ++i) { p0[i] -= d; p1[i] -= d; negm[i] = -mref; }
                if (!first) { const float al = __builtin_amdgcn_exp2f(-d); lsum *= al;
#pragma unroll
                    for (int i = 0; i < 16; ++i) { o0[i] *= al; o1[i] *= al; } }
            }
            float ps = 0.f;
#pragma unroll
            for (int i = 0; i < 16; ++i) { p0[i] = __builtin_amdgcn_exp2f(p0[i]); p1[i] = __builtin_amdgcn_exp2f(p1[i]); ps += p0[i] + p1[i]; }
            lsum += ps;
            __builtin_amdgcn_s_setprio(1);
#pragma unroll
            for (int j = 0; j < 4; ++j) {
                const int half = j >> 1, jj = j & 1;
                u32x4 pb;
                if (half == 0) { pb.x = cvtpk(p0[8 * jj + 0], p0[8 * jj + 1]); pb.y = cvtpk(p0[8 * jj + 2], p0[8 * jj + 3]); pb.z = cvtpk(p0[8 * jj + 4], p0[8 * jj + 5]); pb.w = cvtpk(p0[8 * jj + 6], p0[8 * jj + 7]); }
                else { pb.x = cvtpk(p1[8 * jj + 0], p1[8 * jj + 1]); pb.y = cvtpk(p1[8 * jj + 2], p1[8 * jj + 3]); pb.z = cvtpk(p1[8 * jj + 4], p1[8 * jj + 5]); pb.w = cvtpk(p1[8 * jj + 6], p1[8 * jj + 7]); }
                const bf16x8 pf = __builtin_bit_cast(bf16x8, pb);
                const int kvo = half * 32 + jj * 16 + 4 * hi;
                { const u32x2 lo = *(const LAS u32x2*)(Vb + r32 * RS + kvo), hi2 = *(const LAS u32x2*)(Vb + r32 * RS + kvo + 8);
                  const u32x4 av = {lo.x, lo.y, hi2.x, hi2.y}; o0 = __builtin_amdgcn_mfma_f32_32x32x16_bf16(__builtin_bit_cast(bf16x8, av), pf, o0, 0, 0, 0); }
                { const u32x2 lo = *(const LAS u32x2*)(Vb + (32 + r32) * RS + kvo), hi2 = *(const LAS u32x2*)(Vb + (32 + r32) * RS + kvo + 8);
                  const u32x4 av = {lo.x, lo.y, hi2.x, hi2.y}; o1 = __builtin_amdgcn_mfma_f32_32x32x16_bf16(__builtin_bit_cast(bf16x8, av), pf, o1, 0, 0, 0); }
            }
            __builtin_amdgcn_s_setprio(0);
        }
        lsum += __shfl_xor(lsum, 32);
        const float il = 1.0f / lsum;
        bf16_t* op = MG + (size_t)qrow * 1024 + 768 + hq * 64;
#pragma unroll
        for (int a = 0; a < 4; ++a) {
            u32x2 w; w.x = cvtpk(o0[4 * a] * il, o0[4 * a + 1] * il); w.y = cvtpk(o0[4 * a + 2] * il, o0[4 * a + 3] * il); *(u32x2*)(op + 8 * a + 4 * hi) = w;
            u32x2 w2; w2.x = cvtpk(o1[4 * a] * il, o1[4 * a + 1] * il); w2.y = cvtpk(o1[4 * a + 2] * il, o1[4 * a + 3] * il); *(u32x2*)(op + 32 + 8 * a + 4 * hi) = w2;
        }
        __syncthreads();
    }
}
#define FIDX(i) ((i) ^ ((((i) >> 5) & 3) * 5) ^ ((((i) >> 6) & 1) << 4))
constexpr int FFT_BUF_BYTES = NFFT * 8, FFT_WHI_OFF = FFT_BUF_BYTES, FFT_WLO_OFF = FFT_WHI_OFF + 128 * 8;
__device__ __forceinline__ f32x2 fft_tw(const LAS f32x2* whi, const LAS f32x2* wlo, int t) { return cmul(whi[t >> 6], wlo[t & 63]); }
__device__ __forceinline__ void fft_fwd(LAS f32x2* buf, const LAS f32x2* whi, const LAS f32x2* wlo, int tid) {
    for (int s = 0; s < 7; ++s) {
        const int lq = 12 - 2 * s, q = 1 << lq;
        __syncthreads();
#pragma unroll 4
        for (int i = 0; i < 8; ++i) { const int id = tid + 512 * i; const int j = id & (q - 1), blk = id >> lq; const int i0 = (blk << (lq + 2)) + j;
            const int x0 = FIDX(i0), x1 = FIDX(i0 + q), x2 = FIDX(i0 + 2 * q), x3 = FIDX(i0 + 3 * q);
            const f32x2 a0 = buf[x0], a1 = buf[x1], a2 = buf[x2], a3 = buf[x3];
            const f32x2 w1 = fft_tw(whi, wlo, j << (2 * s)); const f32x2 w2 = cmul(w1, w1);
            const f32x2 b0 = a0 + a2, b2 = cmul(a0 - a2, w1), b1 = a1 + a3; const f32x2 t3 = cmul(a1 - a3, w1); const f32x2 b3 = {t3.y, -t3.x};
            buf[x0] = b0 + b1; buf[x1] = cmul(b0 - b1, w2); buf[x2] = b2 + b3; buf[x3] = cmul(b2 - b3, w2); }
    }
    __syncthreads();
}
__device__ __forceinline__ void fft_inv(LAS f32x2* buf, const LAS f32x2* whi, const LAS f32x2* wlo, int tid) {
    for (int s = 6; s >= 0; --s) {
        const int lq = 12 - 2 * s, q = 1 << lq;
        __syncthreads();
#pragma unroll 4
        for (int i = 0; i < 8; ++i) { const int id = tid + 512 * i; const int j = id & (q - 1), blk = id >> lq; const int i0 = (blk << (lq + 2)) + j;
            const int x0 = FIDX(i0), x1 = FIDX(i0 + q), x2 = FIDX(i0 + 2 * q), x3 = FIDX(i0 + 3 * q);
            const f32x2 c0 = buf[x0], c1 = buf[x1], c2 = buf[x2], c3 = buf[x3];
            const f32x2 w1 = fft_tw(whi, wlo, j << (2 * s)); const f32x2 w2 = cmul(w1, w1);
            const f32x2 t1 = cmulc(c1, w2), t3 = cmulc(c3, w2);
            const f32x2 b0 = c0 + t1, b1 = c0 - t1, b2 = c2 + t3, b3 = c2 - t3;
            const f32x2 u2 = cmulc(b2, w1); const f32x2 u3c = cmulc(b3, w1); const f32x2 u3 = {-u3c.y, u3c.x};
            buf[x0] = b0 + u2; buf[x2] = b0 - u2; buf[x1] = b1 + u3; buf[x3] = b1 - u3; }
    }
    __syncthreads();
}
__device__ __forceinline__ int brev14(int k) { return (int)(__builtin_bitreverse32((unsigned)k) >> 18); }
__device__ __forceinline__ void pc_hyena(const int wave_s_, const P& p, int l, LAS unsigned char* lds) { unsigned char* const wsb = lndp(p.ws); const int tidx_ = tid_of(wave_s_); const int bidx_ = lnds((int)blockIdx.x);
    const int tid = tidx_;
    LAS f32x2* buf = (LAS f32x2*)lds; LAS f32x2* whi = (LAS f32x2*)(lds + FFT_WHI_OFF); LAS f32x2* wlo = (LAS f32x2*)(lds + FFT_WLO_OFF);
    const f32x2* tw = (const f32x2*)(wsb + WS_TW);
    __syncthreads();
    if (tid < 128) whi[tid] = tw[tid * 64]; else if (tid < 192) wlo[tid - 128] = tw[tid - 128];
    const bf16_t* VXT = (const bf16_t*)(wsb + WS_VXT); float* Z1 = (float*)(wsb + WS_Z1); bf16_t* Z2T = (bf16_t*)(wsb + WS_Z2T);
    for (int ch = bidx_; ch < 256; ch += gridDim.x) {
        for (int o = 0; o < 2; ++o) {
            float* filt = (float*)(wsb + WS_FILT) + (size_t)(ch * 2 + o) * 2 * LSEQ;
            const float* hf = filt; const float* hb = filt + LSEQ;
            __syncthreads();
            for (int m = tid; m < NFFT; m += 512) { f32x2 v;
                if (m < NFFT / 2) v = *(const f32x2*)(hf + 2 * m);
                else { const int r = 2 * LSEQ - 2 * m - 2; const f32x2 t = *(const f32x2*)(hb + r); v = (f32x2){m == NFFT / 2 ? 0.f : t.y, t.x}; }
                buf[FIDX(m)] = v; }
            fft_fwd(buf, whi, wlo, tid);
            f32x4* ksp = (f32x4*)filt;
            const float sc = 1.0f / (float)NFFT;
            for (int ph2 = tid; ph2 < NFFT / 2; ph2 += 512) {
                if (ph2 == 0) { const f32x2 a = buf[0], b = buf[1]; ksp[0] = (f32x4){a.x * sc, a.y * sc, b.x * sc, b.y * sc}; }
                else { const int k = brev14(2 * ph2); const int q1 = 2 * ph2, q2 = brev14(NFFT - k); const f32x2 A = buf[FIDX(q1)], B = cconj(buf[FIDX(q2)]);
                    const f32x2 E = (A + B) * (0.5f * sc), D = (A - B) * (0.5f * sc); ksp[ph2] = (f32x4){E.x, E.y, D.y, -D.x}; }
            }
            __syncthreads();
            const bf16_t* zb = VXT + (size_t)ch * LSEQ; const float* z1 = Z1 + (size_t)ch * LSEQ;
            for (int m = tid; m < NFFT; m += 512) { f32x2 v = {0.f, 0.f};
                if (m < NFFT / 2) { if (o == 0) { const unsigned w = *(const unsigned*)(zb + 2 * m); v = (f32x2){bflo(w), bfhi(w)}; } else v = *(const f32x2*)(z1 + 2 * m); }
                buf[FIDX(m)] = v; }
            fft_fwd(buf, whi, wlo, tid);
            for (int ph2 = tid; ph2 < NFFT / 2; ph2 += 512) {
                const f32x4 ks = ksp[ph2];
                if (ph2 == 0) { const f32x2 a = buf[0], b = buf[1];
                    buf[0] = (f32x2){a.x * ks[0] + a.y * ks[1], a.x * ks[1] + a.y * ks[0]};
                    buf[1] = (f32x2){b.x * ks[2] - b.y * ks[3], b.x * ks[3] + b.y * ks[2]}; }
                else { const int k = brev14(2 * ph2); const int p1 = FIDX(2 * ph2), p2 = FIDX(brev14(NFFT - k)); const f32x2 A = buf[p1], B = cconj(buf[p2]);
                    const f32x2 Ez = (A + B) * 0.5f, Dz = (A - B) * 0.5f; const f32x2 Oz = {Dz.y, -Dz.x};
                    const f32x2 Ek = {ks[0], ks[1]}, Ok = {ks[2], ks[3]};
                    const f32x2 Ey = cmul(Ez, Ek) + cmul(fft_tw(whi, wlo, k), cmul(Oz, Ok)); const f32x2 Oy = cmul(Ez, Ok) + cmul(Oz, Ek);
                    buf[p1] = (f32x2){Ey.x - Oy.y, Ey.y + Oy.x};
                    buf[p2] = (f32x2){Ey.x + Oy.y, Oy.x - Ey.y}; }
            }
            fft_inv(buf, whi, wlo, tid);
            const float fb = PIN(20)[(l * 2 + o) * 256 + ch];
            const bf16_t* gt = VXT + (size_t)((o + 1) * 256 + ch) * LSEQ;
            for (int m = tid; m < NFFT / 2; m += 512) { const f32x2 y = buf[FIDX(m)]; f32x2 zp;
                if (o == 0) { const unsigned w = *(const unsigned*)(zb + 2 * m); zp = (f32x2){bflo(w), bfhi(w)}; } else zp = *(const f32x2*)(z1 + 2 * m);
                const unsigned gw = *(const unsigned*)(gt + 2 * m);
                const f32x2 zn = {bflo(gw) * (y.x + fb * zp.x), bfhi(gw) * (y.y + fb * zp.y)};
                if (o == 0) *(f32x2*)(Z1 + (size_t)ch * LSEQ + 2 * m) = zn; else *(unsigned*)(Z2T + (size_t)ch * LSEQ + 2 * m) = pk2(zn.x, zn.y); }
            __syncthreads();
        }
    }
}

__device__ __forceinline__ float gelu_tanh(float x) { const float u = 0.7978845608028654f * (x + 0.044715f * x * x * x); return 0.5f * x * (1.0f + tanhf(u)); }
template <int NT> __device__ __forceinline__ void s5out_item(unsigned char* wsb, int g, int ct, int n0, int lane) {
    const bf16_t* U = (const bf16_t*)(wsb + WS_U); const float* HIN = (const float*)(wsb + WS_HIN); bf16_t* GB = (bf16_t*)(wsb + WS_GBUF);
    const int m = lane & 15, kq = lane >> 4;
    f32x4 acc[NT];
#pragma unroll
    for (int n = 0; n < NT; ++n) acc[n] = (f32x4){0.f, 0.f, 0.f, 0.f};
    const int chunk = ct * 16 + m;
    for (int dir = 0; dir < 2; ++dir) {
        const int dg = dir * 16 + g;
        const bf16_t* KI = (const bf16_t*)(wsb + WS_S5M + (size_t)dg * 256 * KiB) + (size_t)n0 * 16 * 256; const bf16_t* CC = (const bf16_t*)(wsb + WS_S5M + (size_t)dg * 256 * KiB) + 65536 + 32768 + (size_t)n0 * 16 * 128;
#pragma unroll 2
        for (int ks = 0; ks < 8; ++ks) { const int k0 = ks * 32 + 8 * kq;
            const bf16x8 a = *(const bf16x8*)(U + (size_t)(chunk * 16 + (k0 >> 4)) * NIN + 768 + g * 16 + (k0 & 15));
#pragma unroll
            for (int n = 0; n < NT; ++n) { const bf16x8 b = *(const bf16x8*)(KI + (size_t)(n * 16 + m) * 256 + k0); acc[n] = __builtin_amdgcn_mfma_f32_16x16x32_bf16(a, b, acc[n], 0, 0, 0); } }
#pragma unroll 2
        for (int ks = 0; ks < 4; ++ks) { const int k0 = ks * 32 + 8 * kq;
            const float* hp = HIN + ((size_t)dg * NCH + chunk) * 128 + k0; const f32x4 h0 = *(const f32x4*)hp, h1 = *(const f32x4*)(hp + 4);
            u32x4 aw; aw.x = pk2(h0[0], h0[1]); aw.y = pk2(h0[2], h0[3]); aw.z = pk2(h1[0], h1[1]); aw.w = pk2(h1[2], h1[3]);
            const bf16x8 a = __builtin_bit_cast(bf16x8, aw);
#pragma unroll
            for (int n = 0; n < NT; ++n) { const bf16x8 b = *(const bf16x8*)(CC + (size_t)(n * 16 + m) * 128 + k0); acc[n] = __builtin_amdgcn_mfma_f32_16x16x32_bf16(a, b, acc[n], 0, 0, 0); } }
    }
#pragma unroll
    for (int n = 0; n < NT; ++n)
#pragma unroll
        for (int i = 0; i < 4; ++i) { const int row = (ct * 16 + 4 * kq + i) * 16 + n0 + n; GB[(size_t)row * 256 + g * 16 + m] = (bf16_t)f2bf(gelu_tanh(acc[n][i])); }
}
__device__ __forceinline__ void pd_s5out(const int wave_s_, const P& p, int l) { unsigned char* const wsb = lndp(p.ws); const int tidx_ = tid_of(wave_s_); const int bidx_ = lnds((int)blockIdx.x);
    const int lane = tidx_ & 63, wave = tidx_ >> 6, gw = bidx_ * 8 + wave, NGW = gridDim.x * 8;
    for (int it = gw; it < 16 * 64 * 2; it += NGW) s5out_item<8>(wsb, it >> 7, 1 + ((it >> 1) & 63), (it & 1) * 8, lane);
    if (wave == 0 && l + 1 < NLAYER) for (int it = bidx_; it < 16 * 16; it += gridDim.x) s5out_item<1>(wsb, it >> 4, 0, it & 15, lane);
}
__device__ __forceinline__ void pd_hytrans(const int wave_s_, const P& p, LAS unsigned char* lds) { unsigned char* const wsb = lndp(p.ws); const int tidx_ = tid_of(wave_s_); const int bidx_ = lnds((int)blockIdx.x);
    const int tid = tidx_;
    const bf16_t* Z2T = (const bf16_t*)(wsb + WS_Z2T); bf16_t* MG = (bf16_t*)(wsb + WS_MERGED);
    LAS bf16_t* tile = (LAS bf16_t*)lds;
    for (int item = bidx_; item < 256 * 4; item += gridDim.x) {
        const int c0 = (item & 3) * 64, t0 = (item >> 2) * 64;
        __syncthreads();
        { const int c = tid >> 3, t8 = (tid & 7) * 8; const u32x4 w = *(const u32x4*)(Z2T + (size_t)(c0 + c) * LSEQ + t0 + t8);
          LAS unsigned* d = (LAS unsigned*)(tile + c * 66 + t8); d[0] = w.x; d[1] = w.y; d[2] = w.z; d[3] = w.w; }
        __syncthreads();
        { const int t = tid >> 3, c8 = (tid & 7) * 8; unsigned short e[8];
#pragma unroll
          for (int i = 0; i < 8; ++i) e[i] = tile[(c8 + i) * 66 + t];
          u32x4 w; w.x = e[0] | ((unsigned)e[1] << 16); w.y = e[2] | ((unsigned)e[3] << 16); w.z = e[4] | ((unsigned)e[5] << 16); w.w = e[6] | ((unsigned)e[7] << 16);
          *(u32x4*)(MG + (size_t)(LCTX + t0 + t) * 1024 + c0 + c8) = w; }
    }
    __syncthreads();
}
__device__ __forceinline__ void pd2_glu(const int wave_s_, const P& p, int l) { unsigned char* const wsb = lndp(p.ws); const int tidx_ = tid_of(wave_s_); const int bidx_ = lnds((int)blockIdx.x);
    const int lane = tidx_ & 63, wave = tidx_ >> 6, gw = bidx_ * 8 + wave, NGW = gridDim.x * 8, r32 = lane & 31, hi = lane >> 5;
    const bf16_t* GB = (const bf16_t*)(wsb + WS_GBUF); const bf16_t* GLUT = (const bf16_t*)(wsb + WS_GLUT); bf16_t* MG = (bf16_t*)(wsb + WS_MERGED);
    const float* gb = PIN(30) + l * 256;
    if (l + 1 < NLAYER) ctx_gemm16<2>(GB, 256, GLUT, 256, 256, MG + 256, 1024, nullptr, GB, gb, (wave == 1 ? bidx_ : 1 << 30), gridDim.x, lane);
    for (int it = gw; it < 512 * 8; it += NGW) {
        const int rt = 8 + (it >> 3), ct = it & 7;
        f32x16 acc;
#pragma unroll
        for (int i = 0; i < 16; ++i) acc[i] = 0.f;
#pragma unroll 8
        for (int ks = 0; ks < 16; ++ks) { const int k0 = ks * 16 + 8 * hi;
            const bf16x8 a = *(const bf16x8*)(GB + (size_t)(rt * 32 + r32) * 256 + k0); const bf16x8 b = *(const bf16x8*)(GLUT + (size_t)(ct * 32 + r32) * 256 + k0);
            acc = __builtin_amdgcn_mfma_f32_32x32x16_bf16(a, b, acc, 0, 0, 0); }
        const int col = ct * 32 + r32; const float bias = gb[col];
#pragma unroll
        for (int i = 0; i < 16; ++i) { const int row = rt * 32 + (i & 3) + 8 * (i >> 2) + 4 * hi; const float gv = bf1(GB[(size_t)row * 256 + col]);
            const float sg = 1.0f / (1.0f + expf(-(acc[i] + bias))); MG[(size_t)row * 1024 + 256 + col] = (bf16_t)f2bf(gv * sg); }
    }
}

#define XB_TMO      128
#define XB_XCNT(j)  (256  + 64 * (j))
#define XB_XSUB(j)  (1280 + 64 * (j))
#define XB_XGEN(j)  (2304 + 64 * (j))
#define XB_TOP      3328
#define XB_TOPGEN   3392
#define XCD_BAR_WORDS 3456
#define XB_SPIN_CAP (1u << 18)

__device__ __forceinline__ unsigned xb_ld(unsigned* p)              { return __hip_atomic_load(p, __ATOMIC_RELAXED, __HIP_MEMORY_SCOPE_AGENT); }
__device__ __forceinline__ unsigned xb_add(unsigned* p, unsigned v) { return __hip_atomic_fetch_add(p, v, __ATOMIC_RELAXED, __HIP_MEMORY_SCOPE_AGENT); }
__device__ __forceinline__ unsigned xb_xcc_id() { return (unsigned)__builtin_amdgcn_s_getreg((3 << 11) | 20) & 0xFu; }
#define XB_SPIN(cond, bar) do { unsigned _sp = 0; while (cond) { __builtin_amdgcn_s_sleep(1); \
    if ((++_sp & 255u) == 0u) { if (xb_ld(&(bar)[XB_TMO])) break; if (_sp > XB_SPIN_CAP) { atomicAdd(&(bar)[XB_TMO], 1u); break; } } } } while (0)

struct XcdBarrier {
    unsigned* bar; unsigned x;
    volatile LAS unsigned* st;
};

__device__ __forceinline__ XcdBarrier xcd_barrier_post(unsigned* bar, volatile LAS unsigned* st, int tid) {
    XcdBarrier b; b.bar = bar; b.x = xb_xcc_id(); b.st = st;
    if (tid == 0) (void)xb_add(&bar[XB_XCNT(b.x)], 1u);
    return b;
}
__device__ __forceinline__ void xcd_barrier_complete(unsigned* bar, unsigned x, unsigned& nloc, unsigned& nx) {
    const unsigned G = gridDim.x * gridDim.y * gridDim.z;
    unsigned sum, cnt, mine, sp = 0u;
    for (;;) {
        sum = 0u; cnt = 0u; mine = 0u;
#pragma unroll
        for (unsigned j = 0; j < 16; ++j) { const unsigned c = xb_ld(&bar[XB_XCNT(j)]); sum += c; cnt += (c > 0u) ? 1u : 0u; mine = (j == x) ? c : mine; }
        if (sum == G) break;
        __builtin_amdgcn_s_sleep(1);
        if ((++sp & 255u) == 0u) { if (xb_ld(&bar[XB_TMO])) break; if (sp > XB_SPIN_CAP) { atomicAdd(&bar[XB_TMO], 1u); break; } }
    }
    nloc = mine > 0u ? mine : 1u; nx = cnt > 0u ? cnt : 1u;
}

__device__ __forceinline__ void xcd_barrier(const XcdBarrier& b, int tid) {
    asm volatile("s_waitcnt vmcnt(0)" ::: "memory");
    __syncthreads();
    if (tid == 0) {
        unsigned* bar = b.bar;
        __builtin_amdgcn_s_waitcnt(0);
        unsigned nloc = b.st[0], nx = b.st[1];
        if (nloc == 0u) { xcd_barrier_complete(bar, b.x, nloc, nx); b.st[0] = nloc; b.st[1] = nx; }
        const unsigned old = xb_add(&bar[XB_XSUB(b.x)], 1u);
        const unsigned gen = old / nloc;
        if (old + 1u == (gen + 1u) * nloc) {
            __builtin_amdgcn_fence(__ATOMIC_RELEASE, "agent");
            asm volatile("s_waitcnt vmcnt(0)" ::: "memory");
            const unsigned og = xb_add(&bar[XB_TOP], 1u);
            const unsigned tg = og / nx;
            if (og + 1u == (tg + 1u) * nx) xb_add(&bar[XB_TOPGEN], 1u);
            else XB_SPIN(xb_ld(&bar[XB_TOPGEN]) == tg, bar);
            __builtin_amdgcn_fence(__ATOMIC_ACQUIRE, "agent");
            xb_add(&bar[XB_XGEN(b.x)], 1u);
            asm volatile("s_waitcnt vmcnt(0)" ::: "memory");
        } else {
            XB_SPIN(xb_ld(&bar[XB_XGEN(b.x)]) == gen, bar);
            __builtin_amdgcn_fence(__ATOMIC_ACQUIRE, "agent");
            asm volatile("s_waitcnt vmcnt(0)" ::: "memory");
        }
    }
    __syncthreads();
}

__device__ __forceinline__ void grid_bar(unsigned* ctr, unsigned target, int tid) {
    asm volatile("s_waitcnt vmcnt(0) lgkmcnt(0)" ::: "memory");
    __syncthreads();
    if (tid == 0) {
        __builtin_amdgcn_fence(__ATOMIC_RELEASE, "agent");
        asm volatile("s_waitcnt vmcnt(0)" ::: "memory");
        __hip_atomic_fetch_add(ctr, 1u, __ATOMIC_RELAXED, __HIP_MEMORY_SCOPE_AGENT);
        while (__hip_atomic_load(ctr, __ATOMIC_RELAXED, __HIP_MEMORY_SCOPE_AGENT) < target) __builtin_amdgcn_s_sleep(2);
        __builtin_amdgcn_fence(__ATOMIC_ACQUIRE, "agent");
        asm volatile("s_waitcnt vmcnt(0)" ::: "memory");
    }
    __syncthreads();
}
#define PH_BEGIN if (ph >= lo && ph < hi) { unsigned char* const wsb = lndp(p.ws); const int tidx_ = tid_of(wave_s_); const int bidx_ = lnds((int)blockIdx.x); (void)tidx_; (void)bidx_;
#define PH_END   if (ph + 1 < hi) { xcd_barrier(xb, tid_of(wave_s_)); } } ++ph;
#define PH_END0  if (ph + 1 < hi) grid.sync(); } ++ph;
template <int l> __device__ __forceinline__ void layer_phases(const int wave_s_, const P& p, LAS unsigned char* lds, const int lo, const int hi, int& ph, const XcdBarrier& xb) {

        PH_BEGIN
            { float* ss1 = (float*)(wsb + WS_SS1); float* ss2 = (float*)(wsb + WS_SS2); const int t0_ = tid_of(wave_s_);
              for (int i = bidx_ * 512 + t0_; i < R; i += gridDim.x * 512) { ss1[i] = 0.f; ss2[i] = 0.f; } }
            { pg8::Gemm g{(const pg8::bf16_t*)(wsb + WS_H), (const pg8::bf16_t*)(wsb + WS_WIN), R, NIN, DM, tidx_}; pg8::StaticOrder S; S.init(R, NIN, gridDim.x, bidx_);
              pg8::EpiBf16<0> E{(pg8::bf16_t*)(wsb + WS_U), NIN};
              pg8::gemm_phase<pg8::EpiBf16<0>, pg8::StaticOrder, true, true>(lds, g, S, E); }
            __syncthreads();
            { pg8::Gemm g{(const pg8::bf16_t*)(wsb + WS_H2L), (const pg8::bf16_t*)(wsb + WS_W3T), LSEQ, 1024, 128, tid_of(wave_s_)}; pg8::StaticOrder S; S.init(LSEQ, 1024, gridDim.x, bidx_);
              pg8::EpiFilt E{(float*)(wsb + WS_FILT), PIN(19) + l * 1024};
              pg8::gemm_phase<pg8::EpiFilt, pg8::StaticOrder, false, false>(lds, g, S, E); }
            __syncthreads();
            pa_ctxtaps(wave_s_, p, l);
        PH_END
        PH_BEGIN
            pb_attprep(wave_s_, p, l); pb_s5local(wave_s_, p); pb_pool(wave_s_, p, l, lds); pb_shortconv(wave_s_, p, l, lds); pb_ctxhyena(wave_s_, p, l, lds);
        PH_END
        PH_BEGIN
            pc_s5carry(wave_s_, p, lds); pc_attention(wave_s_, p, lds); pc_hyena(wave_s_, p, l, lds);
        PH_END
        PH_BEGIN
            pd_s5out(wave_s_, p, l); pd_hytrans(wave_s_, p, lds);
        PH_END
        PH_BEGIN
            pd2_glu(wave_s_, p, l);
        PH_END
        PH_BEGIN
            { pg8::Gemm g{(const pg8::bf16_t*)(wsb + WS_MERGED) + (size_t)LCTX * DM, (const pg8::bf16_t*)(wsb + WS_WOUT), LSEQ, DM, DM, tidx_}; pg8::StaticOrder S; S.init(LSEQ, DM, gridDim.x, bidx_);
              pg8::EpiSumsq E{(pg8::bf16_t*)(wsb + WS_OL) + (size_t)LCTX * DM, DM, (float*)(wsb + WS_SS1) + LCTX};
              pg8::gemm_phase<pg8::EpiSumsq, pg8::StaticOrder, true, true>(lds, g, S, E); }
            __syncthreads();
            if (l + 1 < NLAYER) { const int t2_ = tid_of(wave_s_); unsigned char* const ws2 = lndp(p.ws);
              ctx_gemm16<0>((const bf16_t*)(ws2 + WS_MERGED), DM, (const bf16_t*)(ws2 + WS_WOUT), DM, DM, (bf16_t*)(ws2 + WS_OL), DM, (float*)(ws2 + WS_SS1), nullptr, nullptr, bidx_ * 8 + (t2_ >> 6), gridDim.x * 8, t2_ & 63); }
        PH_END
        PH_BEGIN
            ew_phase(wave_s_, p, 1, l);
        PH_END
        PH_BEGIN
            { pg8::Gemm g{(const pg8::bf16_t*)(wsb + WS_H) + (size_t)LCTX * DM, (const pg8::bf16_t*)(wsb + WS_W1), LSEQ, FF, DM, tidx_}; pg8::StaticOrder S; S.init(LSEQ, FF, gridDim.x, bidx_);
              pg8::EpiBf16<1> E{(pg8::bf16_t*)(wsb + WS_HID) + (size_t)LCTX * FF, FF};
              pg8::gemm_phase<pg8::EpiBf16<1>, pg8::StaticOrder, true, true>(lds, g, S, E); }
            __syncthreads();
            if (l + 1 < NLAYER) { const int t2_ = tid_of(wave_s_); unsigned char* const ws2 = lndp(p.ws);
              ctx_gemm16<1>((const bf16_t*)(ws2 + WS_H), DM, (const bf16_t*)(ws2 + WS_W1), FF, DM, (bf16_t*)(ws2 + WS_HID), FF, nullptr, nullptr, nullptr, bidx_ * 8 + (t2_ >> 6), gridDim.x * 8, t2_ & 63); }
        PH_END
        PH_BEGIN
            { pg8::Gemm g{(const pg8::bf16_t*)(wsb + WS_HID) + (size_t)LCTX * FF, (const pg8::bf16_t*)(wsb + WS_W2), LSEQ, DM, FF, tidx_}; pg8::StaticOrder S; S.init(LSEQ, DM, gridDim.x, bidx_);
              pg8::EpiSumsq E{(pg8::bf16_t*)(wsb + WS_OL) + (size_t)LCTX * DM, DM, (float*)(wsb + WS_SS2) + LCTX};
              pg8::gemm_phase<pg8::EpiSumsq, pg8::StaticOrder, true, true>(lds, g, S, E); }
            __syncthreads();
            if (l + 1 < NLAYER) { const int t2_ = tid_of(wave_s_); unsigned char* const ws2 = lndp(p.ws);
              ctx_gemm16<0>((const bf16_t*)(ws2 + WS_HID), FF, (const bf16_t*)(ws2 + WS_W2), DM, FF, (bf16_t*)(ws2 + WS_OL), DM, (float*)(ws2 + WS_SS2), nullptr, nullptr, bidx_ * 8 + (t2_ >> 6), gridDim.x * 8, t2_ & 63); }
        PH_END
        PH_BEGIN
            ew_phase(wave_s_, p, 2, l);
            if (l + 1 < NLAYER) prep_layer(wave_s_, p, l + 1, lds);
        PH_END
    }
__global__ void __launch_bounds__(512) mega_fwd(P p) {
    extern __shared__ __attribute__((aligned(16))) unsigned char lds_raw[];
    LAS unsigned char* lds = (LAS unsigned char*)lds_raw;
    cg::grid_group grid = cg::this_grid();
    const int wave_s_ = __builtin_amdgcn_readfirstlane((int)threadIdx.x >> 6);
    const int lo = p.lo, hi = p.hi;
    int ph = 0;
    { volatile LAS unsigned* st0 = (volatile LAS unsigned*)(lds + XB_LDS_OFF); if (threadIdx.x < 2) st0[threadIdx.x] = 0u; }
    __syncthreads();
    const XcdBarrier xb = xcd_barrier_post((unsigned*)(p.ws + WS_BAR), (volatile LAS unsigned*)(lds + XB_LDS_OFF), (int)threadIdx.x);
    PH_BEGIN
        pro_mod(wave_s_, p, lds); pro_tables(wave_s_, p); prep_layer(wave_s_, p, 0, lds);
    PH_END0
    PH_BEGIN
        ew_phase(wave_s_, p, 0, 0);
    PH_END
    layer_phases<0>(wave_s_, p, lds, lo, hi, ph, xb);
    layer_phases<1>(wave_s_, p, lds, lo, hi, ph, xb);
    layer_phases<2>(wave_s_, p, lds, lo, hi, ph, xb);
    layer_phases<3>(wave_s_, p, lds, lo, hi, ph, xb);
#undef PH_BEGIN
#undef PH_END
#undef PH_END0
}
constexpr int N_PHASES = 2 + NLAYER * 10;

#ifndef MK_MULTI
#define MK_MULTI 0
#endif
extern "C" void kernel_launch(void* const* d_in, const int* in_sizes, int n_in, void* d_out, int out_size, void* d_ws, size_t ws_size, hipStream_t stream) {
    static int grid = 0;
    if (grid == 0) {
        if (n_in != 37 || out_size != LSEQ * DM || ws_size < WS_END) { fprintf(stderr, "kernel_launch: unexpected shapes (n_in %d out %d ws %zu)\n", n_in, out_size, ws_size); grid = -1; return; }
        int dev = 0, cus = 0, per_cu = 0;
        (void)hipGetDevice(&dev); (void)hipDeviceGetAttribute(&cus, hipDeviceAttributeMultiprocessorCount, dev);
        if (hipFuncSetAttribute((const void*)mega_fwd, hipFuncAttributeMaxDynamicSharedMemorySize, LDS_BYTES) != hipSuccess) { fprintf(stderr, "kernel_launch: hipFuncSetAttribute failed\n"); grid = -1; return; }
        if (hipOccupancyMaxActiveBlocksPerMultiprocessor(&per_cu, (const void*)mega_fwd, 512, LDS_BYTES) != hipSuccess || per_cu < 1) { fprintf(stderr, "kernel_launch: occupancy query gave %d\n", per_cu); per_cu = 1; }
        (void)hipGetLastError();
        grid = cus * 1;
        if (grid <= 0) grid = 256;
    }
    if (grid < 0) return;
    (void)hipMemsetAsync((unsigned char*)d_ws + WS_BAR, 0, 16384, stream);
    P a{};
    for (int i = 0; i < 37; ++i) a.in[i] = (const float*)d_in[i];
    a.out = (float*)d_out; a.ws = (unsigned char*)d_ws;
#if MK_MULTI
    for (int ph = 0; ph < N_PHASES; ++ph) { a.lo = ph; a.hi = ph + 1; hipLaunchKernelGGL(mega_fwd, dim3(grid), dim3(512), LDS_BYTES, stream, a); }
#else
    a.lo = 0; a.hi = N_PHASES;
    void* args[] = {&a};
    hipError_t e = hipLaunchCooperativeKernel((const void*)mega_fwd, dim3(grid), dim3(512), args, LDS_BYTES, stream);
    if (e != hipSuccess) fprintf(stderr, "cooperative launch failed: %s (grid %d)\n", hipGetErrorString(e), grid);
#endif
}
```

Measured before the change: 5.801 ms.

## Rewrite attention with LDS DMA pipelining and skip unused last-layer context work

Replaces the attention phase with a new kernel body. K and V tiles are loaded straight into LDS through global_load_lds across three buffer slots, V is read with transpose reads, and each unit now covers 256 query rows for a single head. Context-token Hyena and context attention are skipped in the last layer, where their output is never used. Also moves S5 prep items onto dedicated blocks, casts pointers to the global address space, and specializes FFT index math with full unrolling. The heavier inline-asm scheduling raises register pressure and makes correctness harder to check.

```diff
diff --git a/kernel.hip b/kernel.hip
--- a/kernel.hip
+++ b/kernel.hip
@@ -249,8 +249,8 @@
 
 struct P { const float* in[37]; float* out; unsigned char* ws; int lo, hi; };
 __device__ __forceinline__ int lnd(int i) { asm volatile("" : "+v"(i)); return __builtin_amdgcn_readfirstlane(i); }
-#define PIN(i) (p.in[lnd(i)])
-__device__ __forceinline__ unsigned char* lndp(unsigned char* q) { unsigned lo = (unsigned)(uintptr_t)q, hi = (unsigned)((uintptr_t)q >> 32); asm volatile("" : "+v"(lo), "+v"(hi)); lo = __builtin_amdgcn_readfirstlane(lo); hi = __builtin_amdgcn_readfirstlane(hi); return (unsigned char*)(((uintptr_t)hi << 32) | (uintptr_t)lo); }
+#define PIN(i) ((const float*)(const __attribute__((address_space(1))) float*)(p.in[lnd(i)]))
+__device__ __forceinline__ unsigned char* lndp(unsigned char* q) { unsigned lo = (unsigned)(uintptr_t)q, hi = (unsigned)((uintptr_t)q >> 32); asm volatile("" : "+v"(lo), "+v"(hi)); lo = __builtin_amdgcn_readfirstlane(lo); hi = __builtin_amdgcn_readfirstlane(hi); return (unsigned char*)(__attribute__((address_space(1))) unsigned char*)(((uintptr_t)hi << 32) | (uintptr_t)lo); }
 
 
 __device__ __forceinline__ unsigned f2bf(float f) { unsigned u = __builtin_bit_cast(unsigned, f); return (u + 0x7fffu + ((u >> 16) & 1u)) >> 16; }
@@ -372,7 +372,9 @@
     constexpr int I_IN = 16 * 56, I_OUT = 16 * 32, I_1 = 16 * 128, I_2 = 64 * 32, I_3 = 1 * 32, I_G = 4 * 8;
     constexpr int NTILE = I_IN + I_OUT + I_1 + I_2 + I_3 + I_G;
     constexpr int N_S5 = 32, N_H2 = 130, N_TR = (NTILE + 7) / 8, N_ITEMS = N_S5 + N_H2 + N_TR;
-    for (int item = bidx_; item < N_ITEMS; item += gridDim.x) {
+    const bool split_ = gridDim.x >= 128;
+    const int item0_ = !split_ ? bidx_ : (bidx_ < N_S5 ? bidx_ : N_S5 + bidx_ - N_S5), step_ = !split_ ? (int)gridDim.x : (bidx_ < N_S5 ? N_ITEMS : (int)gridDim.x - N_S5);
+    for (int item = item0_; item < N_ITEMS; item += step_) {
         __syncthreads();
         if (item < N_S5) {
             LAS f32x2* pw = (LAS f32x2*)lds;
@@ -591,7 +593,7 @@
     const bf16_t* U = (const bf16_t*)(wsb + WS_U); bf16_t* MG = (bf16_t*)(wsb + WS_MERGED); const float* KCT = (const float*)(wsb + WS_KCT);
     LAS float* zc = (LAS float*)lds; LAS float* x1c = zc + 256; LAS float* x2c = zc + 512; LAS float* kc = zc + 768; LAS float* part = zc + 1280;
     const float* cw = PIN(12) + (size_t)l * 3 * 768; const float* cb = PIN(13) + l * 768;
-    for (int ch = bidx_; ch < 256; ch += gridDim.x) {
+    for (int ch = (l + 1 < NLAYER ? bidx_ : 256); ch < 256; ch += gridDim.x) {
         __syncthreads();
         if (tid < 256) { const int t = tid;
 #pragma unroll
@@ -651,108 +653,250 @@
     }
     __syncthreads();
 }
-typedef __bf16 bf16x2_t __attribute__((ext_vector_type(2)));
-__device__ __forceinline__ unsigned cvtpk(float lo, float hi) { f32x2 v = {lo, hi}; bf16x2_t b = __builtin_convertvector(v, bf16x2_t); return __builtin_bit_cast(unsigned, b); }
-constexpr float ATT_THR = 10.0f;
-__device__ __forceinline__ void pc_attention(const int wave_s_, const P& p, LAS unsigned char* lds) { unsigned char* const wsb = lndp(p.ws); const int tidx_ = tid_of(wave_s_); const int bidx_ = lnds((int)blockIdx.x);
-    const int tid = tidx_, lane = tid & 63, wave = tid >> 6, r32 = lane & 31, hi = lane >> 5;
-    const bf16_t* U = (const bf16_t*)(wsb + WS_U); const bf16_t* QN = (const bf16_t*)(wsb + WS_QN); const bf16_t* KN = (const bf16_t*)(wsb + WS_KN); bf16_t* MG = (bf16_t*)(wsb + WS_MERGED);
-    constexpr int RS = 72;
-    LAS bf16_t* Ks = (LAS bf16_t*)lds;
-    LAS bf16_t* Vs = Ks + 2 * 64 * RS;
-    for (int unit = bidx_; unit < 260; unit += gridDim.x) {
-        int kh, qb; if (unit < 256) { kh = unit & 1; qb = 2 + (unit >> 1); } else { kh = unit & 1; qb = (unit - 256) >> 1; }
-        const int nt = qb < 2 ? 4 : 260;
-        const int hq = kh * 2 + (wave >> 2); const int qrow = qb * 128 + (wave & 3) * 32 + r32;
-        bf16x8 qr[4];
-#pragma unroll
-        for (int dk = 0; dk < 4; ++dk) qr[dk] = *(const bf16x8*)(QN + (size_t)qrow * 256 + hq * 64 + dk * 16 + hi * 8);
-        f32x16 o0, o1, negm;
-#pragma unroll
-        for (int i = 0; i < 16; ++i) { o0[i] = 0.f; o1[i] = 0.f; negm[i] = 0.f; }
-        float mref = 0.f, lsum = 0.f;
-        const int klr = tid >> 3, kseg = (tid & 7) * 8;
-        const int vlr = lane, vseg = wave * 8;
-        const bf16_t* kg = KN + (size_t)klr * 128 + kh * 64 + kseg; const bf16_t* vg = U + (size_t)vlr * NIN + 1664 + kh * 64 + vseg;
-        u32x4 kreg = *(const u32x4*)kg, vreg = *(const u32x4*)vg;
-        __syncthreads();
-        for (int t = 0; t < nt; ++t) {
-            const int buf = t & 1;
-            LAS bf16_t* Kb = Ks + buf * 64 * RS; LAS bf16_t* Vb = Vs + buf * 64 * RS;
-            *(LAS u32x4*)(Kb + klr * RS + kseg) = kreg;
-            { LAS bf16_t* vd = Vb + vseg * RS + vlr;
-              vd[0 * RS] = (bf16_t)(vreg.x & 0xffffu); vd[1 * RS] = (bf16_t)(vreg.x >> 16); vd[2 * RS] = (bf16_t)(vreg.y & 0xffffu); vd[3 * RS] = (bf16_t)(vreg.y >> 16);
-              vd[4 * RS] = (bf16_t)(vreg.z & 0xffffu); vd[5 * RS] = (bf16_t)(vreg.z >> 16); vd[6 * RS] = (bf16_t)(vreg.w & 0xffffu); vd[7 * RS] = (bf16_t)(vreg.w >> 16); }
-            if (t + 1 < nt) { kreg = *(const u32x4*)(kg + (size_t)(t + 1) * 64 * 128); vreg = *(const u32x4*)(vg + (size_t)(t + 1) * 64 * NIN); }
-            __syncthreads();
-            f32x16 p0, p1;
-            __builtin_amdgcn_s_setprio(1);
-#pragma unroll
-            for (int dk = 0; dk < 4; ++dk) {
-                const bf16x8 a0 = *(const LAS bf16x8*)(Kb + r32 * RS + dk * 16 + hi * 8);
-                const bf16x8 a1 = *(const LAS bf16x8*)(Kb + (32 + r32) * RS + dk * 16 + hi * 8);
-                if (dk == 0) { p0 = __builtin_amdgcn_mfma_f32_32x32x16_bf16(a0, qr[0], negm, 0, 0, 0); p1 = __builtin_amdgcn_mfma_f32_32x32x16_bf16(a1, qr[0], negm, 0, 0, 0); }
-                else { p0 = __builtin_amdgcn_mfma_f32_32x32x16_bf16(a0, qr[dk], p0, 0, 0, 0); p1 = __builtin_amdgcn_mfma_f32_32x32x16_bf16(a1, qr[dk], p1, 0, 0, 0); }
-            }
-            __builtin_amdgcn_s_setprio(0);
-            float mx = fmaxf(fmaxf(p0[0], p0[1]), p1[0]);
-#pragma unroll
-            for (int i = 2; i < 16; i += 2) mx = fmaxf(fmaxf(mx, p0[i]), p0[i + 1]);
-#pragma unroll
-            for (int i = 1; i < 15; i += 2) mx = fmaxf(fmaxf(mx, p1[i]), p1[i + 1]);
-            mx = fmaxf(mx, p1[15]);
-            mx = fmaxf(mx, __shfl_xor(mx, 32));
-            const bool first = (t == 0);
-            if (first || __any(mx > ATT_THR)) {
-                const float d = first ? mx : fmaxf(mx, 0.f);
-                mref += d;
-#pragma unroll
-                for (int i = 0; i < 16; ++i) { p0[i] -= d; p1[i] -= d; negm[i] = -mref; }
-                if (!first) { const float al = __builtin_amdgcn_exp2f(-d); lsum *= al;
-#pragma unroll
-                    for (int i = 0; i < 16; ++i) { o0[i] *= al; o1[i] *= al; } }
-            }
-            float ps = 0.f;
-#pragma unroll
-            for (int i = 0; i < 16; ++i) { p0[i] = __builtin_amdgcn_exp2f(p0[i]); p1[i] = __builtin_amdgcn_exp2f(p1[i]); ps += p0[i] + p1[i]; }
-            lsum += ps;
-            __builtin_amdgcn_s_setprio(1);
-#pragma unroll
-            for (int j = 0; j < 4; ++j) {
-                const int half = j >> 1, jj = j & 1;
-                u32x4 pb;
-                if (half == 0) { pb.x = cvtpk(p0[8 * jj + 0], p0[8 * jj + 1]); pb.y = cvtpk(p0[8 * jj + 2], p0[8 * jj + 3]); pb.z = cvtpk(p0[8 * jj + 4], p0[8 * jj + 5]); pb.w = cvtpk(p0[8 * jj + 6], p0[8 * jj + 7]); }
-                else { pb.x = cvtpk(p1[8 * jj + 0], p1[8 * jj + 1]); pb.y = cvtpk(p1[8 * jj + 2], p1[8 * jj + 3]); pb.z = cvtpk(p1[8 * jj + 4], p1[8 * jj + 5]); pb.w = cvtpk(p1[8 * jj + 6], p1[8 * jj + 7]); }
-                const bf16x8 pf = __builtin_bit_cast(bf16x8, pb);
-                const int kvo = half * 32 + jj * 16 + 4 * hi;
-                { const u32x2 lo = *(const LAS u32x2*)(Vb + r32 * RS + kvo), hi2 = *(const LAS u32x2*)(Vb + r32 * RS + kvo + 8);
-                  const u32x4 av = {lo.x, lo.y, hi2.x, hi2.y}; o0 = __builtin_amdgcn_mfma_f32_32x32x16_bf16(__builtin_bit_cast(bf16x8, av), pf, o0, 0, 0, 0); }
-                { const u32x2 lo = *(const LAS u32x2*)(Vb + (32 + r32) * RS + kvo), hi2 = *(const LAS u32x2*)(Vb + (32 + r32) * RS + kvo + 8);
-                  const u32x4 av = {lo.x, lo.y, hi2.x, hi2.y}; o1 = __builtin_amdgcn_mfma_f32_32x32x16_bf16(__builtin_bit_cast(bf16x8, av), pf, o1, 0, 0, 0); }
-            }
-            __builtin_amdgcn_s_setprio(0);
-        }
-        lsum += __shfl_xor(lsum, 32);
-        const float il = 1.0f / lsum;
-        bf16_t* op = MG + (size_t)qrow * 1024 + 768 + hq * 64;
-#pragma unroll
-        for (int a = 0; a < 4; ++a) {
-            u32x2 w; w.x = cvtpk(o0[4 * a] * il, o0[4 * a + 1] * il); w.y = cvtpk(o0[4 * a + 2] * il, o0[4 * a + 3] * il); *(u32x2*)(op + 8 * a + 4 * hi) = w;
-            u32x2 w2; w2.x = cvtpk(o1[4 * a] * il, o1[4 * a + 1] * il); w2.y = cvtpk(o1[4 * a + 2] * il, o1[4 * a + 3] * il); *(u32x2*)(op + 32 + 8 * a + 4 * hi) = w2;
-        }
-        __syncthreads();
-    }
+namespace attn_body {
+using bf16=unsigned short;
+using bf16x8=__attribute__((ext_vector_type(8)))short;
+using s16x4=__attribute__((ext_vector_type(4)))short;
+using f32x16=__attribute__((ext_vector_type(16)))float;
+using u32x4=__attribute__((ext_vector_type(4)))unsigned;
+constexpr int D=64, QP=256, KP=128, VP=1792, OP=1024;
+constexpr int NW=8,QBLK=32,QB=QBLK*NW,KVBLK=64;
+constexpr int ATTN_UNIT_ROWS=QB;
+__device__ __forceinline__ int crow(int r,int hi){return (r&3)+8*(r>>2)+4*hi;}
+#define SBAR() __builtin_amdgcn_sched_barrier(0)
+__device__ __forceinline__ void cmask(f32x16&p0,f32x16&p1,int jb,int qrel,int hi){
+  const float NEG=-INFINITY; int kb=64*jb+4*hi;
+  #pragma unroll
+  for(int r=0;r<16;++r){int kv=kb+(r&3)+8*(r>>2); if(kv>qrel)p0[r]=NEG; if(kv+32>qrel)p1[r]=NEG;}
+}
+
+constexpr int NSLOT=3, SLOTB=8192;
+constexpr int LDS_K=0, LDS_V=NSLOT*SLOTB, LDS_WS=2*NSLOT*SLOTB, LDS_OST=LDS_WS+NW*64*4, LDS_BYTES=LDS_OST+NW*4096;
+constexpr float C2=0.125f*1.4426950408889634f;
+__device__ __forceinline__ void glds16(const void*gsrc,unsigned lds_dst){unsigned keep;
+  asm volatile("s_mov_b32 %0, m0\n\ts_mov_b32 m0, %2\n\ts_nop 0\n\tglobal_load_lds_dwordx4 %1, off\n\ts_mov_b32 m0, %0":"=&s"(keep):"v"(gsrc),"s"(lds_dst):"memory");}
+__device__ __forceinline__ float max3f(float a,float b,float c){float r;asm("v_max3_f32 %0, %1, %2, %3":"=v"(r):"v"(a),"v"(b),"v"(c));return r;}
+__device__ __forceinline__ float max2f(float a,float b){float r;asm("v_max_f32_e32 %0, %1, %2":"=v"(r):"v"(a),"v"(b));return r;}
+__device__ __forceinline__ float fadd_s(float a,float b){float r;asm("v_add_f32_e32 %0, %1, %2":"=v"(r):"v"(a),"v"(b));return r;}
+__device__ __forceinline__ float fsub_s(float a,float b){float r;asm("v_sub_f32_e32 %0, %1, %2":"=v"(r):"v"(a),"v"(b));return r;}
+typedef float f32x2_t __attribute__((ext_vector_type(2))); typedef __bf16 bf16x2_t __attribute__((ext_vector_type(2)));
+__device__ __forceinline__ unsigned cvtpk_s(float lo,float hi){f32x2_t v={lo,hi};bf16x2_t b=__builtin_convertvector(v,bf16x2_t);return __builtin_bit_cast(unsigned,b);}
+#define WAIT_BAR(N) asm volatile("s_waitcnt vmcnt(" #N ") lgkmcnt(0)\n\ts_barrier":::"memory")
+
+__device__ __forceinline__ void qkt(f32x16&p0,f32x16&p1,const char*Kslot,const bf16x8*qr,const f32x16&negm,int r32,int hi){
+  const char*kb=Kslot+hi*1024+r32*16;
+  #pragma unroll
+  for(int d0=0;d0<4;++d0){
+    const bf16x8 b0=*reinterpret_cast<const bf16x8*>(kb+d0*2048);
+    const bf16x8 b1=*reinterpret_cast<const bf16x8*>(kb+d0*2048+512);
+    if(d0==0){p0=__builtin_amdgcn_mfma_f32_32x32x16_bf16(b0,qr[0],negm,0,0,0);p1=__builtin_amdgcn_mfma_f32_32x32x16_bf16(b1,qr[0],negm,0,0,0);}
+    else{p0=__builtin_amdgcn_mfma_f32_32x32x16_bf16(b0,qr[d0],p0,0,0,0);p1=__builtin_amdgcn_mfma_f32_32x32x16_bf16(b1,qr[d0],p1,0,0,0);}}
+}
+typedef __attribute__((address_space(3))) const char* lds_cptr;
+typedef short v4i16_t __attribute__((ext_vector_type(4)));
+__device__ __forceinline__ void kload8(bf16x8*kf,lds_cptr kp){
+  kf[0]=*(const __attribute__((address_space(3))) bf16x8*)(kp);      kf[1]=*(const __attribute__((address_space(3))) bf16x8*)(kp+512);
+  kf[2]=*(const __attribute__((address_space(3))) bf16x8*)(kp+2048); kf[3]=*(const __attribute__((address_space(3))) bf16x8*)(kp+2560);
+  kf[4]=*(const __attribute__((address_space(3))) bf16x8*)(kp+4096); kf[5]=*(const __attribute__((address_space(3))) bf16x8*)(kp+4608);
+  kf[6]=*(const __attribute__((address_space(3))) bf16x8*)(kp+6144); kf[7]=*(const __attribute__((address_space(3))) bf16x8*)(kp+6656);
+}
+__device__ __forceinline__ void kload2(bf16x8*kf,lds_cptr kp,int j){ kf[2*j]=*(const __attribute__((address_space(3))) bf16x8*)(kp+j*2048); kf[2*j+1]=*(const __attribute__((address_space(3))) bf16x8*)(kp+j*2048+512); }
+__device__ __forceinline__ s16x4 vtr(lds_cptr p){ return __builtin_bit_cast(s16x4,__builtin_amdgcn_ds_read_tr16_b64_v4i16((__attribute__((address_space(3))) v4i16_t*)p)); }
+__device__ __forceinline__ float rowmax(const f32x16&p0,const f32x16&p1){
+  float a=max3f(p0[0],p0[1],p1[0]),b=max3f(p0[2],p0[3],p1[1]);a=max3f(a,p1[2],p1[3]);
+  #pragma unroll
+  for(int r=4;r<16;r+=4){a=max3f(a,p0[r],p0[r+1]);b=max3f(b,p0[r+2],p0[r+3]);a=max3f(a,p1[r],p1[r+1]);b=max3f(b,p1[r+2],p1[r+3]);}
+  const float m=max2f(a,b);
+  auto rr=__builtin_amdgcn_permlane32_swap(__float_as_uint(m),__float_as_uint(m),false,false);
+  return max2f(__uint_as_float(rr[0]),__uint_as_float(rr[1]));
+}
+__device__ __forceinline__ void pv(f32x16*o,int vb,bf16x8 pa0,bf16x8 pa1,bf16x8 pa2,bf16x8 pa3){
+  #pragma unroll
+  for(int d0=0;d0<2;++d0){s16x4 lo[4],hi[4];
+    #pragma unroll
+    for(int ks=0;ks<4;++ks){
+      asm volatile("ds_read_b64_tr_b16 %0,%1 offset:%c2":"=&v"(lo[ks]):"v"(vb),"i"(d0*4096+ks*1024):"memory");
+      asm volatile("ds_read_b64_tr_b16 %0,%1 offset:%c2":"=&v"(hi[ks]):"v"(vb),"i"(d0*4096+ks*1024+512):"memory");}
+    asm volatile("s_waitcnt lgkmcnt(0)":::"memory");SBAR();
+    #define PK(k) (bf16x8){lo[k][0],lo[k][1],lo[k][2],lo[k][3],hi[k][0],hi[k][1],hi[k][2],hi[k][3]}
+    o[d0]=__builtin_amdgcn_mfma_f32_32x32x16_bf16(pa0,PK(0),o[d0],0,0,0);
+    o[d0]=__builtin_amdgcn_mfma_f32_32x32x16_bf16(pa1,PK(1),o[d0],0,0,0);
+    o[d0]=__builtin_amdgcn_mfma_f32_32x32x16_bf16(pa2,PK(2),o[d0],0,0,0);
+    o[d0]=__builtin_amdgcn_mfma_f32_32x32x16_bf16(pa3,PK(3),o[d0],0,0,0);
+    #undef PK
+  }
+}
+
+#ifndef ATTN_STORE16
+#define ATTN_STORE16(p,v) (*(u32x4*)(p)=(v))
+#endif
+template<int THRL> __device__ __forceinline__ void attn_unit(const int tid,const int qrow0,const int NT,const bf16*Q,const bf16*__restrict__ K,const bf16*__restrict__ V,bf16*O,char*shm){
+  const int lane=tid&63,r32=lane&31,hi=lane>>5; const int wid=__builtin_amdgcn_readfirstlane(tid>>6);
+  const bf16*Qw=Q+(long)(qrow0+wid*QBLK)*QP;
+  const bf16*Kh=K,*Vh=V;
+  const unsigned lds0=(unsigned)(uintptr_t)shm;
+  float*wsf=(float*)(shm+LDS_WS)+wid*64;
+  const bf16*ksrc=Kh+(long)lane*KP+wid*8;
+  const bf16*vsrc=Vh+(long)(16*(wid&3)+(lane>>2))*VP+(wid>>2)*32+(lane&3)*8;
+  const unsigned kdst=lds0+LDS_K+wid*1024, vdst=lds0+LDS_V+wid*1024;
+  #define DMA_K(t,slot) glds16(ksrc+(long)(t)*KVBLK*KP,(unsigned)__builtin_amdgcn_readfirstlane(kdst+(slot)))
+  #define DMA_V(t,slot) glds16(vsrc+(long)(t)*KVBLK*VP,(unsigned)__builtin_amdgcn_readfirstlane(vdst+(slot)))
+  const int vb0=(int)(lds0+LDS_V)+((lane>>4)&1)*32+(lane&3)*8+(4*hi+((lane&15)>>2))*64;
+  const char*Kbase=shm+LDS_K; bf16x8 kf[8];
+  const lds_cptr shm3=(lds_cptr)shm; const lds_cptr kp0=shm3+LDS_K+hi*1024+r32*16; const lds_cptr vp0=shm3+LDS_V+((lane>>4)&1)*32+(lane&3)*8+(4*hi+((lane&15)>>2))*64;
+  DMA_K(0,0);DMA_V(0,0);DMA_K(1,SLOTB);
+  bf16x8 qr[4];
+  #pragma unroll
+  for(int d0=0;d0<4;++d0)qr[d0]=*reinterpret_cast<const bf16x8*>(&Qw[(long)r32*QP+d0*16+hi*8]);
+  float mhat=0.f,l_reg=0.f;f32x16 o[2];o[0]=f32x16{};o[1]=f32x16{};f32x16 negm=f32x16{};asm volatile("":"+v"(negm));
+  #define CMASK(P0,P1,t) do{}while(0)
+  bool resc=false;
+  #define START(P0,P1) do{ const float rm=rowmax(P0,P1); resc=false; \
+    { const float dl=rm; mhat=fadd_s(mhat,dl); \
+      _Pragma("unroll") for(int r=0;r<16;++r){P0[r]=fsub_s(P0[r],dl);P1[r]=fsub_s(P1[r],dl);} \
+      _Pragma("unroll") for(int r=0;r<16;++r)negm[r]=-mhat; asm volatile("":"+v"(negm)); } \
+    _Pragma("unroll") for(int r=0;r<16;++r)P0[r]=__builtin_amdgcn_exp2f(P0[r]); }while(0)
+  #define RESC() do{ if(resc){ asm volatile("s_waitcnt lgkmcnt(0)":::"memory"); \
+      _Pragma("unroll") for(int d_=0;d_<2;++d_) _Pragma("unroll") for(int r=0;r<16;++r)o[d_][r]*=wsf[crow(r,hi)]; } }while(0)
+  f32x16 pA0,pA1,pB0,pB1;
+  int sl_prev=0,sl_cur=0,sl_next=SLOTB;
+  #define ROT() do{sl_prev=sl_cur;sl_cur=sl_next;sl_next=(sl_next==(NSLOT-1)*SLOTB)?0:sl_next+SLOTB;}while(0)
+  DMA_K(2,2*SLOTB);
+  WAIT_BAR(3);
+  qkt(pA0,pA1,Kbase,qr,negm,r32,hi);asm volatile("s_nop 15\n\ts_nop 7":"+v"(pA0),"+v"(pA1));CMASK(pA0,pA1,0);
+  START(pA0,pA1);
+  _Pragma("unroll") for(int r=0;r<16;++r)pA1[r]=__builtin_amdgcn_exp2f(pA1[r]);
+  WAIT_BAR(0);
+  DMA_K(3,0);DMA_V(1,SLOTB);
+  ROT();
+  kload8(kf,kp0+sl_cur);
+  WAIT_BAR(2);
+  s16x4 vlo[8],vhi[8]; u32x4 pw0,pw1,pw2,pw3;
+  #define PKW(P,B) cvtpk_s(P[B],P[B+1])
+  #define PAF(k) __builtin_bit_cast(bf16x8,pw##k)
+  #define VFR(i) (bf16x8){vlo[i][0],vlo[i][1],vlo[i][2],vlo[i][3],vhi[i][0],vhi[i][1],vhi[i][2],vhi[i][3]}
+  #define APIN(x) asm volatile("":"+v"(x))
+  #define MX3(a,b,c) __builtin_fmaxf(__builtin_fmaxf((a),(b)),(c))
+  #define GAPA(MF,A0,A1,A2,A3,W0,W1,PW) do{ MF; sacc+=A0; sacc+=A1; sacc+=A2; sacc+=A3; APIN(sacc); W0; W1; APIN(PW); SBAR(); }while(0)
+  #define EX(v) __builtin_amdgcn_exp2f(v)
+  #define GAPB(MF,X,B) do{ MF; X[B]=EX(X[B]); X[B+1]=EX(X[B+1]); X[B+2]=EX(X[B+2]); X[B+3]=EX(X[B+3]); APIN(X); SBAR(); }while(0)
+  #define VRD(i) do{ vlo[i]=vtr(vp_+(((i)>>2)*4096+((i)&3)*1024)); vhi[i]=vtr(vp_+(((i)>>2)*4096+((i)&3)*1024+512)); }while(0)
+  #define KRD(G,j) do{ if(G){ kload2(kf,kp0+sl_next,j); SBAR(); } }while(0)
+  #define STEP(C0,C1,P0,P1,t,GK,GV,GL) do{ SBAR(); \
+    const lds_cptr vp_=vp0+sl_prev; \
+    VRD(0); SBAR(); float sacc=(P0[0]+P0[1]); \
+    GAPA(C0=__builtin_amdgcn_mfma_f32_32x32x16_bf16(kf[0],qr[0],negm,0,0,0), P0[2],P0[3],P0[4],P0[5],     pw0[0]=PKW(P0,0), pw0[1]=PKW(P0,2), pw0); \
+    VRD(4); SBAR(); GAPA(C1=__builtin_amdgcn_mfma_f32_32x32x16_bf16(kf[1],qr[0],negm,0,0,0), P0[6],P0[7],P0[8],P0[9],     pw0[2]=PKW(P0,4), pw0[3]=PKW(P0,6), pw0); \
+    VRD(1); SBAR(); GAPA(C0=__builtin_amdgcn_mfma_f32_32x32x16_bf16(kf[2],qr[1],C0,0,0,0),   P0[10],P0[11],P0[12],P0[13], pw1[0]=PKW(P0,8), pw1[1]=PKW(P0,10), pw1); \
+    VRD(5); SBAR(); GAPA(C1=__builtin_amdgcn_mfma_f32_32x32x16_bf16(kf[3],qr[1],C1,0,0,0),   P0[14],P0[15],P1[0],P1[1],   pw1[2]=PKW(P0,12),pw1[3]=PKW(P0,14), pw1); \
+    VRD(2); SBAR(); GAPA(C0=__builtin_amdgcn_mfma_f32_32x32x16_bf16(kf[4],qr[2],C0,0,0,0),   P1[2],P1[3],P1[4],P1[5],     pw2[0]=PKW(P1,0), pw2[1]=PKW(P1,2), pw2); \
+    VRD(6); SBAR(); GAPA(C1=__builtin_amdgcn_mfma_f32_32x32x16_bf16(kf[5],qr[2],C1,0,0,0),   P1[6],P1[7],P1[8],P1[9],     pw2[2]=PKW(P1,4), pw2[3]=PKW(P1,6), pw2); \
+    VRD(3); SBAR(); GAPA(C0=__builtin_amdgcn_mfma_f32_32x32x16_bf16(kf[6],qr[3],C0,0,0,0),   P1[10],P1[11],P1[12],P1[13], pw3[0]=PKW(P1,8), pw3[1]=PKW(P1,10), pw3); \
+    VRD(7); SBAR(); GAPA(C1=__builtin_amdgcn_mfma_f32_32x32x16_bf16(kf[7],qr[3],C1,0,0,0),   P1[14],P1[15],0.f,0.f,       pw3[2]=PKW(P1,12),pw3[3]=PKW(P1,14), pw3); \
+    l_reg+=sacc; \
+    if(GK){DMA_K((t)+3,sl_cur);} if(GV){DMA_V((t)+1,sl_next);} \
+    CMASK(C0,C1,t); \
+    { float a=MX3(C0[0],C0[1],C1[0]),b=MX3(C0[2],C0[3],C1[1]); a=MX3(a,C1[2],C1[3]); \
+      _Pragma("unroll") for(int r=4;r<16;r+=4){a=MX3(a,C0[r],C0[r+1]);b=MX3(b,C0[r+2],C0[r+3]);a=MX3(a,C1[r],C1[r+1]);b=MX3(b,C1[r+2],C1[r+3]);} \
+      float rm=__builtin_fmaxf(a,b); { auto rr=__builtin_amdgcn_permlane32_swap(__float_as_uint(rm),__float_as_uint(rm),false,false); rm=__builtin_fmaxf(__uint_as_float(rr[0]),__uint_as_float(rr[1])); } \
+      resc=false; \
+      if(__builtin_expect(__any(rm>(float)THRL),0)){ const float dl=__builtin_fmaxf(rm,0.f); mhat+=dl; \
+        _Pragma("unroll") for(int r=0;r<16;++r){C0[r]-=dl;C1[r]-=dl;} \
+        _Pragma("unroll") for(int r=0;r<16;++r)negm[r]=-mhat; asm volatile("":"+v"(negm)); \
+        const float f=__builtin_amdgcn_exp2f(-dl); l_reg*=f; if(hi==0)wsf[r32]=f; resc=true; } } \
+    SBAR(); \
+    GAPB(o[0]=__builtin_amdgcn_mfma_f32_32x32x16_bf16(PAF(0),VFR(0),o[0],0,0,0), C0,0); \
+    GAPB(o[1]=__builtin_amdgcn_mfma_f32_32x32x16_bf16(PAF(0),VFR(4),o[1],0,0,0), C0,4); \
+    KRD(GL,0); GAPB(o[0]=__builtin_amdgcn_mfma_f32_32x32x16_bf16(PAF(1),VFR(1),o[0],0,0,0), C0,8); \
+    KRD(GL,1); GAPB(o[1]=__builtin_amdgcn_mfma_f32_32x32x16_bf16(PAF(1),VFR(5),o[1],0,0,0), C0,12); \
+    KRD(GL,2); GAPB(o[0]=__builtin_amdgcn_mfma_f32_32x32x16_bf16(PAF(2),VFR(2),o[0],0,0,0), C1,0); \
+    KRD(GL,3); GAPB(o[1]=__builtin_amdgcn_mfma_f32_32x32x16_bf16(PAF(2),VFR(6),o[1],0,0,0), C1,4); \
+    GAPB(o[0]=__builtin_amdgcn_mfma_f32_32x32x16_bf16(PAF(3),VFR(3),o[0],0,0,0), C1,8); \
+    GAPB(o[1]=__builtin_amdgcn_mfma_f32_32x32x16_bf16(PAF(3),VFR(7),o[1],0,0,0), C1,12); \
+    }while(0)
+  int t=1;
+  #undef CMASK
+  #define CMASK(P0,P1,t) do{}while(0)
+  for(;t+5<NT;t+=2){
+    STEP(pB0,pB1,pA0,pA1,t,true,true,true);     WAIT_BAR(2); RESC(); ROT();
+    STEP(pA0,pA1,pB0,pB1,t+1,true,true,true);   WAIT_BAR(2); RESC(); ROT();
+  }
+  #undef CMASK
+  #define CMASK(P0,P1,t) do{}while(0)
+  #define ENDW(tt) do{ if((tt)+3<NT){WAIT_BAR(2);} else if((tt)+2<NT){WAIT_BAR(1);} else {WAIT_BAR(0);} }while(0)
+  for(;t+1<NT;t+=2){
+    STEP(pB0,pB1,pA0,pA1,t,(t+3<NT),(t+1<NT),(t+1<NT));       ENDW(t);   RESC(); ROT();
+    STEP(pA0,pA1,pB0,pB1,t+1,(t+4<NT),(t+2<NT),(t+2<NT));     ENDW(t+1); RESC(); ROT();
+  }
+  STEP(pB0,pB1,pA0,pA1,NT-1,false,false,false); RESC();
+  { float sacc=pB0[0]+pB0[1]; _Pragma("unroll") for(int r=2;r<16;++r)sacc+=pB0[r]; _Pragma("unroll") for(int r=0;r<16;++r)sacc+=pB1[r]; l_reg+=sacc;
+    pw0=(u32x4){PKW(pB0,0),PKW(pB0,2),PKW(pB0,4),PKW(pB0,6)};pw1=(u32x4){PKW(pB0,8),PKW(pB0,10),PKW(pB0,12),PKW(pB0,14)};pw2=(u32x4){PKW(pB1,0),PKW(pB1,2),PKW(pB1,4),PKW(pB1,6)};pw3=(u32x4){PKW(pB1,8),PKW(pB1,10),PKW(pB1,12),PKW(pB1,14)};
+    SBAR(); pv(o,vb0+sl_cur,PAF(0),PAF(1),PAF(2),PAF(3)); }
+  #undef PKW
+  #undef PAF
+  #undef VFR
+  #undef APIN
+  #undef MX3
+  #undef GAPA
+  #undef GAPB
+  #undef EX
+  #undef VRD
+  #undef KRD
+  #undef STEP
+  #undef ENDW
+  {auto rr=__builtin_amdgcn_permlane32_swap(__float_as_uint(l_reg),__float_as_uint(l_reg),false,false);l_reg=__uint_as_float(rr[0])+__uint_as_float(rr[1]);}
+  if(hi==0)wsf[32+r32]=l_reg;asm volatile("s_waitcnt lgkmcnt(0)":::"memory");
+  float rli[16];
+  #pragma unroll
+  for(int r=0;r<16;++r)rli[r]=__builtin_amdgcn_rcpf(wsf[32+crow(r,hi)]);
+  bf16*Ow=O+(long)(qrow0+wid*QBLK)*OP;
+  { bf16*stg=(bf16*)(shm+LDS_OST)+wid*2048;
+    #pragma unroll
+    for(int r=0;r<16;++r){const int orow=crow(r,hi);
+      #pragma unroll
+      for(int d0=0;d0<2;++d0)stg[orow*64+d0*32+r32]=(bf16)::f2bf(o[d0][r]*rli[r]);}
+    asm volatile("s_waitcnt lgkmcnt(0)":::"memory");
+    #pragma unroll
+    for(int i=0;i<4;++i){const int row=i*8+(lane>>3),ch=lane&7; const u32x4 v=*(const u32x4*)(stg+row*64+ch*8); ATTN_STORE16(Ow+(long)row*OP+ch*8,v);} }
+  asm volatile("s_waitcnt lgkmcnt(0)\n\ts_barrier":::"memory");
+  #undef DMA_K
+  #undef DMA_V
+  #undef CMASK
+  #undef START
+  #undef RESC
+  #undef ROT
+}
+constexpr int ATTN_LDS_BYTES=LDS_BYTES;
+#undef SBAR
+#undef WAIT_BAR
+}
+
+__device__ __forceinline__ void pc_attention(const int wave_s_, const P& p, int l, char* ldsg) { unsigned char* const wsb = lndp(p.ws); const int tidx_ = tid_of(wave_s_); const int bidx_ = lnds((int)blockIdx.x);
+    const unsigned short* U = (const unsigned short*)(wsb + WS_U); const unsigned short* QN = (const unsigned short*)(wsb + WS_QN); const unsigned short* KN = (const unsigned short*)(wsb + WS_KN); unsigned short* MG = (unsigned short*)(wsb + WS_MERGED);
+    const int nunit = l + 1 < NLAYER ? 260 : 256;
+    __syncthreads();
+    for (int unit = bidx_; unit < nunit; unit += gridDim.x) {
+        int hq, qrow0, nt; if (unit < 256) { hq = unit & 3; qrow0 = LCTX + 256 * (unit >> 2); nt = R / 64; } else { hq = unit - 256; qrow0 = 0; nt = LCTX / 64; }
+        const int kh = hq >> 1;
+        attn_body::attn_unit<8>(tidx_, qrow0, nt, QN + hq * 64, KN + kh * 64, U + 1664 + kh * 64, MG + 768 + hq * 64, ldsg);
+    }
+    __syncthreads();
 }
 #define FIDX(i) ((i) ^ ((((i) >> 5) & 3) * 5) ^ ((((i) >> 6) & 1) << 4))
 constexpr int FFT_BUF_BYTES = NFFT * 8, FFT_WHI_OFF = FFT_BUF_BYTES, FFT_WLO_OFF = FFT_WHI_OFF + 128 * 8;
 __device__ __forceinline__ f32x2 fft_tw(const LAS f32x2* whi, const LAS f32x2* wlo, int t) { return cmul(whi[t >> 6], wlo[t & 63]); }
+#define FFT_IDX4(i0, lq, q, x0, x1, x2, x3) int x0 = FIDX(i0), x1, x2, x3; \
+    if ((lq) >= 7) { x1 = x0 + (q); x2 = x0 + 2 * (q); x3 = x0 + 3 * (q); } \
+    else if ((lq) == 6) { x1 = FIDX((i0) + 64); x2 = x0 + 128; x3 = x1 + 128; } \
+    else { x1 = FIDX((i0) + (q)); x2 = FIDX((i0) + 2 * (q)); x3 = FIDX((i0) + 3 * (q)); }
 __device__ __forceinline__ void fft_fwd(LAS f32x2* buf, const LAS f32x2* whi, const LAS f32x2* wlo, int tid) {
+#pragma unroll
     for (int s = 0; s < 7; ++s) {
         const int lq = 12 - 2 * s, q = 1 << lq;
         __syncthreads();
 #pragma unroll 4
         for (int i = 0; i < 8; ++i) { const int id = tid + 512 * i; const int j = id & (q - 1), blk = id >> lq; const int i0 = (blk << (lq + 2)) + j;
-            const int x0 = FIDX(i0), x1 = FIDX(i0 + q), x2 = FIDX(i0 + 2 * q), x3 = FIDX(i0 + 3 * q);
+            FFT_IDX4(i0, lq, q, x0, x1, x2, x3)
             const f32x2 a0 = buf[x0], a1 = buf[x1], a2 = buf[x2], a3 = buf[x3];
             const f32x2 w1 = fft_tw(whi, wlo, j << (2 * s)); const f32x2 w2 = cmul(w1, w1);
             const f32x2 b0 = a0 + a2, b2 = cmul(a0 - a2, w1), b1 = a1 + a3; const f32x2 t3 = cmul(a1 - a3, w1); const f32x2 b3 = {t3.y, -t3.x};
@@ -761,12 +905,13 @@
     __syncthreads();
 }
 __device__ __forceinline__ void fft_inv(LAS f32x2* buf, const LAS f32x2* whi, const LAS f32x2* wlo, int tid) {
+#pragma unroll
     for (int s = 6; s >= 0; --s) {
         const int lq = 12 - 2 * s, q = 1 << lq;
         __syncthreads();
 #pragma unroll 4
         for (int i = 0; i < 8; ++i) { const int id = tid + 512 * i; const int j = id & (q - 1), blk = id >> lq; const int i0 = (blk << (lq + 2)) + j;
-            const int x0 = FIDX(i0), x1 = FIDX(i0 + q), x2 = FIDX(i0 + 2 * q), x3 = FIDX(i0 + 3 * q);
+            FFT_IDX4(i0, lq, q, x0, x1, x2, x3)
             const f32x2 c0 = buf[x0], c1 = buf[x1], c2 = buf[x2], c3 = buf[x3];
             const f32x2 w1 = fft_tw(whi, wlo, j << (2 * s)); const f32x2 w2 = cmul(w1, w1);
             const f32x2 t1 = cmulc(c1, w2), t3 = cmulc(c3, w2);
@@ -989,7 +1134,7 @@
 #define PH_BEGIN if (ph >= lo && ph < hi) { unsigned char* const wsb = lndp(p.ws); const int tidx_ = tid_of(wave_s_); const int bidx_ = lnds((int)blockIdx.x); (void)tidx_; (void)bidx_;
 #define PH_END   if (ph + 1 < hi) { xcd_barrier(xb, tid_of(wave_s_)); } } ++ph;
 #define PH_END0  if (ph + 1 < hi) grid.sync(); } ++ph;
-template <int l> __device__ __forceinline__ void layer_phases(const int wave_s_, const P& p, LAS unsigned char* lds, const int lo, const int hi, int& ph, const XcdBarrier& xb) {
+template <int l> __device__ __forceinline__ void layer_phases(const int wave_s_, const P& p, LAS unsigned char* lds, char* ldsg, const int lo, const int hi, int& ph, const XcdBarrier& xb) {
 
         PH_BEGIN
             { float* ss1 = (float*)(wsb + WS_SS1); float* ss2 = (float*)(wsb + WS_SS2); const int t0_ = tid_of(wave_s_);
@@ -1008,7 +1153,7 @@
             pb_attprep(wave_s_, p, l); pb_s5local(wave_s_, p); pb_pool(wave_s_, p, l, lds); pb_shortconv(wave_s_, p, l, lds); pb_ctxhyena(wave_s_, p, l, lds);
         PH_END
         PH_BEGIN
-            pc_s5carry(wave_s_, p, lds); pc_attention(wave_s_, p, lds); pc_hyena(wave_s_, p, l, lds);
+            pc_s5carry(wave_s_, p, lds); pc_attention(wave_s_, p, l, ldsg); pc_hyena(wave_s_, p, l, lds);
         PH_END
         PH_BEGIN
             pd_s5out(wave_s_, p, l); pd_hytrans(wave_s_, p, lds);
@@ -1064,10 +1209,10 @@
     PH_BEGIN
         ew_phase(wave_s_, p, 0, 0);
     PH_END
-    layer_phases<0>(wave_s_, p, lds, lo, hi, ph, xb);
-    layer_phases<1>(wave_s_, p, lds, lo, hi, ph, xb);
-    layer_phases<2>(wave_s_, p, lds, lo, hi, ph, xb);
-    layer_phases<3>(wave_s_, p, lds, lo, hi, ph, xb);
+    layer_phases<0>(wave_s_, p, lds, (char*)lds_raw, lo, hi, ph, xb);
+    layer_phases<1>(wave_s_, p, lds, (char*)lds_raw, lo, hi, ph, xb);
+    layer_phases<2>(wave_s_, p, lds, (char*)lds_raw, lo, hi, ph, xb);
+    layer_phases<3>(wave_s_, p, lds, (char*)lds_raw, lo, hi, ph, xb);
 #undef PH_BEGIN
 #undef PH_END
 #undef PH_END0
```

New measurement: 5.217 ms. -10.1%, faster.
